# Optimization experiments

Measured on AMD Instinct MI355X. Metric: run time of the kernel, lower is better.

Reference implementation:

```python
"""Hybrid YOCO-style decoder trunk: Hawk/Griffin RG-LRU layers followed by forgetting-attention (FoX) layers that share one K/V.

Inputs:  x (BATCH, SEQ, D_MODEL) float32 residual stream plus all parameters (see setup_inputs).
Output:  (BATCH, SEQ, D_MODEL) residual stream after DEPTH layers, meta tokens removed.

Per layer (single mixer sub-layer, Mamba-style widened branch):
  h = RMSNorm(x); [u | g] = h @ W_in; y = mixer(u); x = x + (y * silu(g)) @ W_out
Layers 0..DEPTH//2-1: mixer A = causal depthwise conv(4) + RG-LRU scan.
Layers DEPTH//2..DEPTH-1: mixer B = forgetting attention with QK-norm; keys, values and
forget gates are produced once from RMSNorm(stream after the last A layer) and shared.
"""
import jax, jax.numpy as jnp
from jax import lax

D_MODEL = 1024
BATCH = 8
SEQ = 2048
DEPTH = 4

N_META = 16
N_A_LAYERS = DEPTH // 2
N_B_LAYERS = DEPTH - N_A_LAYERS
LRU_WIDTH = D_MODEL
LRU_BLOCKS = 4
LRU_BLOCK = LRU_WIDTH // LRU_BLOCKS
CONV_WIDTH = 4
LRU_C = 8.0
ATTN_HEADS = 8
HEAD_DIM = 128
ATTN_WIDTH = ATTN_HEADS * HEAD_DIM
Q_BLOCK = 128
EPS = 1e-6


def rms_norm(x, g):
    xf = x.astype(jnp.float32)
    return xf * lax.rsqrt(jnp.mean(xf * xf, axis=-1, keepdims=True) + EPS) * g.astype(jnp.float32)


def causal_depthwise_conv(u, w, b):
    T = u.shape[1]
    up = jnp.pad(u, ((0, 0), (CONV_WIDTH - 1, 0), (0, 0)))
    out = b.astype(jnp.float32)
    for k in range(CONV_WIDTH):
        out = out + up[:, k:k + T] * w[k]
    return out


def block_diag_linear(u, w, b):
    B, T, _ = u.shape
    ub = u.reshape(B, T, LRU_BLOCKS, LRU_BLOCK)
    return jnp.einsum('btni,nij->btnj', ub, w).reshape(B, T, LRU_WIDTH) + b


def rg_lru(u, w_r, b_r, w_i, b_i, lam):
    r = jax.nn.sigmoid(block_diag_linear(u, w_r, b_r))
    i = jax.nn.sigmoid(block_diag_linear(u, w_i, b_i))
    log_a = -LRU_C * r * jax.nn.softplus(-lam.astype(jnp.float32))
    a = jnp.exp(log_a)
    mult = jnp.sqrt(-jnp.expm1(2.0 * log_a))
    bterm = mult * i * u

    def combine(left, right):
        a1, b1 = left
        a2, b2 = right
        return a1 * a2, a2 * b1 + b2

    _, h = lax.associative_scan(combine, (a, bterm), axis=1)
    return h


def recurrent_layer(x, g, w_in, conv_w, conv_b, w_r, b_r, w_i, b_i, lam, w_out):
    h = rms_norm(x, g)
    ug = h @ w_in
    u, gate = ug[..., :LRU_WIDTH], ug[..., LRU_WIDTH:]
    u = causal_depthwise_conv(u, conv_w, conv_b)
    y = rg_lru(u, w_r, b_r, w_i, b_i, lam)
    return (y * jax.nn.silu(gate)) @ w_out


def shared_kv(x, g_kv, w_kv, b_f, g_k):
    B, T, _ = x.shape
    h = rms_norm(x, g_kv)
    kvf = h @ w_kv
    k = kvf[..., :ATTN_WIDTH].reshape(B, T, ATTN_HEADS, HEAD_DIM)
    v = kvf[..., ATTN_WIDTH:2 * ATTN_WIDTH].reshape(B, T, ATTN_HEADS, HEAD_DIM)
    f_logit = kvf[..., 2 * ATTN_WIDTH:] + b_f
    k = rms_norm(k, g_k)
    cum = jnp.cumsum(jax.nn.log_sigmoid(f_logit.astype(jnp.float32)), axis=1)
    return (k.transpose(0, 2, 1, 3), v.astype(jnp.float32).transpose(0, 2, 1, 3), cum.transpose(0, 2, 1))


def forgetting_attention(q, k, v, cum):
    T = q.shape[2]
    scale = HEAD_DIM ** -0.5
    neg = jnp.finfo(jnp.float32).min
    bounds = [(0, N_META)] + [(s, min(s + Q_BLOCK, T)) for s in range(N_META, T, Q_BLOCK)]
    outs = []
    for s0, s1 in bounds:
        qb = q[:, :, s0:s1]
        kb = k[:, :, :s1]
        vb = v[:, :, :s1]
        logits = (jnp.einsum('bhqd,bhkd->bhqk', qb, kb) * scale
                  + cum[:, :, s0:s1, None] - cum[:, :, None, :s1])
        mask = jnp.arange(s0, s1)[:, None] >= jnp.arange(s1)[None, :]
        p = jax.nn.softmax(jnp.where(mask, logits, neg), axis=-1)
        outs.append(jnp.einsum('bhqk,bhkd->bhqd', p, vb))
    return jnp.concatenate(outs, axis=2)


def attention_layer(x, g, w_in, g_q, w_out, k, v, cum):
    B, T, _ = x.shape
    h = rms_norm(x, g)
    qg = h @ w_in
    q, gate = qg[..., :ATTN_WIDTH], qg[..., ATTN_WIDTH:]
    q = rms_norm(q.reshape(B, T, ATTN_HEADS, HEAD_DIM), g_q).transpose(0, 2, 1, 3)
    o = forgetting_attention(q, k, v, cum)
    o = o.transpose(0, 2, 1, 3).reshape(B, T, ATTN_WIDTH)
    return (o * jax.nn.silu(gate)) @ w_out


def setup_inputs(seed: int = 0) -> dict:
    key = jax.random.key(seed)
    ks = jax.random.split(key, 24)
    nA, nB = N_A_LAYERS, N_B_LAYERS
    f32 = jnp.float32

    def nrm(k, shape, scale):
        return jax.random.normal(k, shape, f32) * scale

    a8 = jax.random.uniform(ks[10], (nA, LRU_WIDTH), f32, 0.9, 0.999)
    a = a8 ** (1.0 / LRU_C)
    lam = jnp.log(a) - jnp.log1p(-a)
    b_f = jnp.linspace(1.0, 5.0, ATTN_HEADS, dtype=f32) + nrm(ks[14], (ATTN_HEADS,), 0.1)
    return {
        "x": nrm(ks[0], (BATCH, SEQ, D_MODEL), 1.0),
        "meta_tokens": nrm(ks[1], (N_META, D_MODEL), 1.0),
        "a_norm": 1.0 + nrm(ks[2], (nA, D_MODEL), 0.02),
        "a_w_in": nrm(ks[3], (nA, D_MODEL, 2 * LRU_WIDTH), D_MODEL ** -0.5),
        "a_conv_w": nrm(ks[4], (nA, CONV_WIDTH, LRU_WIDTH), CONV_WIDTH ** -0.5),
        "a_conv_b": nrm(ks[5], (nA, LRU_WIDTH), 0.01),
        "a_w_r": nrm(ks[6], (nA, LRU_BLOCKS, LRU_BLOCK, LRU_BLOCK), LRU_BLOCK ** -0.5),
        "a_b_r": nrm(ks[7], (nA, LRU_WIDTH), 0.01),
        "a_w_i": nrm(ks[8], (nA, LRU_BLOCKS, LRU_BLOCK, LRU_BLOCK), LRU_BLOCK ** -0.5),
        "a_b_i": nrm(ks[9], (nA, LRU_WIDTH), 0.01),
        "a_lambda": lam,
        "a_w_out": nrm(ks[11], (nA, LRU_WIDTH, D_MODEL), LRU_WIDTH ** -0.5),
        "kv_norm": 1.0 + nrm(ks[12], (D_MODEL,), 0.02),
        "w_kv": nrm(ks[13], (D_MODEL, 2 * ATTN_WIDTH + ATTN_HEADS), D_MODEL ** -0.5),
        "b_f": b_f,
        "k_norm": 1.0 + nrm(ks[15], (HEAD_DIM,), 0.02),
        "b_norm": 1.0 + nrm(ks[16], (nB, D_MODEL), 0.02),
        "b_w_in": nrm(ks[17], (nB, D_MODEL, 2 * ATTN_WIDTH), D_MODEL ** -0.5),
        "q_norm": 1.0 + nrm(ks[18], (nB, HEAD_DIM), 0.02),
        "b_w_out": nrm(ks[19], (nB, ATTN_WIDTH, D_MODEL), ATTN_WIDTH ** -0.5),
    }


def reference(x, meta_tokens, a_norm, a_w_in, a_conv_w, a_conv_b, a_w_r, a_b_r, a_w_i, a_b_i,
              a_lambda, a_w_out, kv_norm, w_kv, b_f, k_norm, b_norm, b_w_in, q_norm, b_w_out):
    B = x.shape[0]
    meta = jnp.broadcast_to(meta_tokens[None].astype(x.dtype), (B, N_META, D_MODEL))
    h = jnp.concatenate([meta, x], axis=1)
    k = v = cum = None
    for l in range(DEPTH):
        if l < N_A_LAYERS:
            out = recurrent_layer(h, a_norm[l], a_w_in[l], a_conv_w[l], a_conv_b[l], a_w_r[l],
                                  a_b_r[l], a_w_i[l], a_b_i[l], a_lambda[l], a_w_out[l])
        else:
            if l == N_A_LAYERS:
                k, v, cum = shared_kv(h, kv_norm, w_kv, b_f, k_norm)
            j = l - N_A_LAYERS
            out = attention_layer(h, b_norm[j], b_w_in[j], q_norm[j], b_w_out[j], k, v, cum)
        h = h + out.astype(h.dtype)
    return h[:, N_META:]
```

## Files before the change

kernel.hip:

```cpp
#include <hip/hip_runtime.h>
#include <hip/hip_bf16.h>
#include <cstdio>
#include <cstdint>

#define GAS __attribute__((address_space(1)))
#define LAS __attribute__((address_space(3)))
typedef unsigned short bf16_t;
typedef short bf16x8 __attribute__((ext_vector_type(8)));
typedef float f32x4 __attribute__((ext_vector_type(4)));
typedef float f32x2 __attribute__((ext_vector_type(2)));
typedef unsigned u32x4 __attribute__((ext_vector_type(4)));
typedef unsigned u32x2 __attribute__((ext_vector_type(2)));
typedef GAS unsigned gu32;

constexpr int NB = 8, SEQ = 2048, DM = 1024, NMETA = 16, TP = 2112, MPOS = 48, RPOS = 64, MROWS = NB * SEQ;
constexpr int NH = 8, HD = 128;
constexpr float EPS = 1e-6f;
constexpr float SCALE = 0.08838834764831845f;
constexpr int NWAVES = 8, NTHREADS = 512;
constexpr int NPHASES = 13;

#ifndef GEMM_FAST
#define GEMM_FAST 1
#endif
#ifndef ATTN_FAST
#define ATTN_FAST 1
#endif
#ifndef SCAN_FAST
#define SCAN_FAST 1
#endif
#ifndef PROBE_PHASE
#define PROBE_PHASE (-1)
#define PROBE_REP 1
#endif
#define NREP(k) ((k) == PROBE_PHASE ? PROBE_REP : 1)
#ifndef PANEL_SYNC
#define PANEL_SYNC 1
#endif
#ifndef MK_PER_PHASE
#define MK_PER_PHASE 0
#endif

constexpr size_t MiB = 1u << 20;
constexpr size_t WS_CTL = 0, CTL_ZERO_BYTES = 1 * MiB;
constexpr int CW_PANEL = 10240, CW_METAF = 13312;
constexpr int CW_TMO = 0, CW_CODE = 1, CW_BAR = 4096, CW_Q = 8192;
constexpr size_t CTL_SS = 65536;
constexpr size_t CTL_SSM = CTL_SS + 4 * MROWS * 4;
static_assert(CTL_SSM + 4 * 16 * 4 <= CTL_ZERO_BYTES, "ctl");
constexpr size_t WS_WA = 2 * MiB;
constexpr size_t WA_STRIDE = 7 * MiB, WA_WR = 4 * MiB, WA_WI = 4 * MiB + 512 * 1024, WA_WOUT = 5 * MiB;
constexpr size_t WS_WKVQ = 16 * MiB;
constexpr size_t WS_WINB1 = 24 * MiB;
constexpr size_t WS_WOUTB = 28 * MiB;
constexpr size_t WS_WF = 32 * MiB;
constexpr size_t WS_XFM = 32 * MiB + 65536;
constexpr size_t WS_LS = 33 * MiB;
constexpr size_t ACT_BYTES = (size_t)NB * TP * DM * 2;
constexpr size_t WS_XB = 34 * MiB, WS_U = 67 * MiB, WS_G = 100 * MiB, WS_YG = 133 * MiB, WS_K = 166 * MiB, WS_V = 199 * MiB, WS_END = 232 * MiB;
static_assert(ACT_BYTES == 33 * MiB, "act");

constexpr int RING_BYTES = 131072;
constexpr int EPI_OFF = RING_BYTES, EPI_BYTES = 8192;
constexpr int LDSCTL_OFF = EPI_OFF + EPI_BYTES, MISC_OFF = LDSCTL_OFF + 320;
constexpr int LDS_BYTES = 147456;
static_assert(MISC_OFF + 128 <= LDS_BYTES, "lds");

#define RLX_AGENT __ATOMIC_RELAXED, __HIP_MEMORY_SCOPE_AGENT
#define LDS_WAIT() asm volatile("s_waitcnt lgkmcnt(0)" ::: "memory")
__device__ __forceinline__ unsigned f2bf(float f) { unsigned u = __builtin_bit_cast(unsigned, f); return (u + 0x7fffu + ((u >> 16) & 1u)) >> 16; }
__device__ __forceinline__ unsigned pk2(float lo, float hi) { return f2bf(lo) | (f2bf(hi) << 16); }
__device__ __forceinline__ float bflo(unsigned w) { return __uint_as_float(w << 16); }
__device__ __forceinline__ float bfhi(unsigned w) { return __uint_as_float(w & 0xffff0000u); }
__device__ __forceinline__ float bf2f(bf16_t h) { return __uint_as_float((unsigned)h << 16); }
__device__ __forceinline__ float wave_sum(float v) {
#pragma unroll
    for (int o = 1; o < 64; o <<= 1) v += __shfl_xor(v, o);
    return v;
}
__device__ __forceinline__ float half_sum(float v) {
#pragma unroll
    for (int o = 1; o < 32; o <<= 1) v += __shfl_xor(v, o);
    return v;
}
__device__ __forceinline__ int opaque_tid_(int wv64) { unsigned m = ~0u; asm volatile("" : "+s"(m), "+s"(wv64)); return wv64 + (int)__builtin_amdgcn_mbcnt_hi(m, __builtin_amdgcn_mbcnt_lo(m, 0u)); }
#define opaque_tid() opaque_tid_(wv64_)
__device__ __forceinline__ int opaque_bid() { int b = blockIdx.x; asm volatile("" : "+s"(b)); return b; }
__device__ __forceinline__ float sigmoidf_(float x) { return __builtin_amdgcn_rcpf(1.0f + __builtin_amdgcn_exp2f(-1.4426950408889634f * x)); }
__device__ __forceinline__ int prow(int m) { return (m >> 11) * TP + RPOS + (m & 2047); }

#define XB_TMO      128
#define XB_XCNT(j)  (256  + 64 * (j))
#define XB_XSUB(j)  (1280 + 64 * (j))
#define XB_XGEN(j)  (2304 + 64 * (j))
#define XB_TOP      3328
#define XB_TOPGEN   3392
#define XCD_BAR_WORDS 3456
#define XB_SPIN_CAP (1u << 22)
__device__ __forceinline__ unsigned xb_ld(unsigned* p)              { return __hip_atomic_load(p, __ATOMIC_RELAXED, __HIP_MEMORY_SCOPE_AGENT); }
__device__ __forceinline__ unsigned xb_add(unsigned* p, unsigned v) { return __hip_atomic_fetch_add(p, v, __ATOMIC_RELAXED, __HIP_MEMORY_SCOPE_AGENT); }
__device__ __forceinline__ unsigned xb_xcc_id() { return (unsigned)__builtin_amdgcn_s_getreg((3 << 11) | 20) & 0xFu; }
#define XB_SPIN(cond, bar) do { unsigned _sp = 0; while (cond) { __builtin_amdgcn_s_sleep(1); \
    if ((++_sp & 255u) == 0u) { if (xb_ld(&(bar)[XB_TMO])) break; if (_sp > XB_SPIN_CAP) { atomicAdd(&(bar)[XB_TMO], 1u); break; } } } } while (0)
struct XcdBarrier { unsigned* bar; unsigned x; volatile LAS unsigned* st; };
__device__ __forceinline__ XcdBarrier xcd_barrier_post(unsigned* bar, volatile LAS unsigned* st, bool leader) {
    XcdBarrier b; b.bar = bar; b.x = xb_xcc_id(); b.st = st;
    if (leader) (void)xb_add(&bar[XB_XCNT(b.x)], 1u);
    return b;
}
__device__ __forceinline__ void xcd_barrier_complete(unsigned* bar, unsigned x, unsigned& nloc, unsigned& nx) {
    const unsigned G = gridDim.x * gridDim.y * gridDim.z;
    unsigned sum, cnt, mine, sp = 0u;
    for (;;) {
        sum = 0u; cnt = 0u; mine = 0u;
#pragma unroll
        for (unsigned j = 0; j < 16; ++j) { const unsigned c = xb_ld(&bar[XB_XCNT(j)]); sum += c; cnt += (c > 0u) ? 1u : 0u; mine = (j == x) ? c : mine; }
        if (sum == G) break;
        __builtin_amdgcn_s_sleep(1);
        if ((++sp & 255u) == 0u) { if (xb_ld(&bar[XB_TMO])) break; if (sp > XB_SPIN_CAP) { atomicAdd(&bar[XB_TMO], 1u); break; } }
    }
    nloc = mine > 0u ? mine : 1u; nx = cnt > 0u ? cnt : 1u;
}
__device__ __forceinline__ void xcd_barrier(const XcdBarrier& b, bool leader) {
    asm volatile("s_waitcnt vmcnt(0)" ::: "memory");
    __syncthreads();
    if (leader) {
        unsigned* bar = b.bar;
        __builtin_amdgcn_s_waitcnt(0);
        unsigned nloc = b.st[0], nx = b.st[1];
        if (nloc == 0u) { xcd_barrier_complete(bar, b.x, nloc, nx); b.st[0] = nloc; b.st[1] = nx; }
        const unsigned old = xb_add(&bar[XB_XSUB(b.x)], 1u);
        const unsigned gen = old / nloc;
        if (old + 1u == (gen + 1u) * nloc) {
            __builtin_amdgcn_fence(__ATOMIC_RELEASE, "agent");
            asm volatile("s_waitcnt vmcnt(0)" ::: "memory");
            const unsigned og = xb_add(&bar[XB_TOP], 1u);
            const unsigned tg = og / nx;
            __builtin_amdgcn_fence(__ATOMIC_ACQUIRE, "agent");
            if (og + 1u == (tg + 1u) * nx) xb_add(&bar[XB_TOPGEN], 1u);
            else XB_SPIN(xb_ld(&bar[XB_TOPGEN]) == tg, bar);
            xb_add(&bar[XB_XGEN(b.x)], 1u);
            asm volatile("s_waitcnt vmcnt(0)" ::: "memory");
        } else {
            __builtin_amdgcn_fence(__ATOMIC_ACQUIRE, "agent");
            XB_SPIN(xb_ld(&bar[XB_XGEN(b.x)]) == gen, bar);
            asm volatile("s_waitcnt vmcnt(0)" ::: "memory");
        }
    }
    __syncthreads();
}

struct Args { const float* in[20]; float* out; unsigned char* ws; int ph_lo, ph_hi; };
enum { I_X = 0, I_META, I_ANORM, I_AWIN, I_ACONVW, I_ACONVB, I_AWR, I_ABR, I_AWI, I_ABI, I_ALAM, I_AWOUT, I_KVNORM, I_WKV, I_BF, I_KNORM, I_BNORM, I_BWIN, I_QNORM, I_BWOUT };

__device__ __forceinline__ void wait_counter(unsigned* cnt, unsigned need, unsigned* tmo, bool leader) {
    if (leader) {
        __builtin_amdgcn_fence(__ATOMIC_ACQUIRE, "agent");
        unsigned sp = 0;
        while (__hip_atomic_load(cnt, __ATOMIC_RELAXED, __HIP_MEMORY_SCOPE_AGENT) < need) {
            __builtin_amdgcn_s_sleep(1);
            if ((++sp & 255u) == 0u) { if (__hip_atomic_load(tmo, __ATOMIC_RELAXED, __HIP_MEMORY_SCOPE_AGENT)) break; if (sp > (1u << 22)) { atomicAdd(tmo, 1u); break; } }
        }
        asm volatile("s_waitcnt vmcnt(0)" ::: "memory");
    }
    __syncthreads();
}
struct EpiInA {
    const float* ss; const float* ssm; bf16_t* U; bf16_t* G;
    template <bool META> __device__ __forceinline__ void run(int row, int grp, int l32, f32x4 v) const {
        const float s = META ? ssm[row] : ss[row];
        const float rs = 1.0f / sqrtf(s * (1.0f / DM) + EPS);
        v = v * rs;
        int col = grp * 128 + 4 * l32;
        bf16_t* dst = (col < DM) ? U : G; col &= (DM - 1);
        u32x2 w; w.x = pk2(v[0], v[1]); w.y = pk2(v[2], v[3]);
        if (META) {
#pragma unroll
            for (int b = 0; b < NB; ++b) *(u32x2*)(dst + ((size_t)(b * TP + MPOS + row)) * DM + col) = w;
        } else *(u32x2*)(dst + (size_t)prow(row) * DM + col) = w;
    }
};
struct EpiOut {
    const float* base; float* out; float* xfm; bf16_t* XB; float* ssn; float* ssmn; int mode;
    template <bool META> __device__ __forceinline__ void run(int row, int grp, int l32, f32x4 v) const {
        const int col = grp * 128 + 4 * l32;
        const size_t pr = META ? (size_t)(MPOS + row) : (size_t)prow(row);
        f32x4 b;
        if (META) b = *(const f32x4*)(xfm + (size_t)row * DM + col);
        else if (mode == 0) b = *(const f32x4*)(base + (size_t)row * DM + col);
        else { const u32x2 w = *(const u32x2*)(XB + pr * DM + col); b = (f32x4){bflo(w.x), bfhi(w.x), bflo(w.y), bfhi(w.y)}; }
        const f32x4 x = b + v;
        if (META) *(f32x4*)(xfm + (size_t)row * DM + col) = x;
        if (mode == 2) { if (!META) *(f32x4*)(out + (size_t)row * DM + col) = x; }
        else {
            u32x2 w; w.x = pk2(x[0], x[1]); w.y = pk2(x[2], x[3]);
            if (META) __hip_atomic_store((unsigned long long*)(XB + pr * DM + col), ((unsigned long long)w.y << 32) | w.x, __ATOMIC_RELAXED, __HIP_MEMORY_SCOPE_AGENT);
            else *(u32x2*)(XB + pr * DM + col) = w;
            float q = (x[0] * x[0] + x[1] * x[1]) + (x[2] * x[2] + x[3] * x[3]);
            q = half_sum(q);
            if (l32 == 0) atomicAdd(META ? (ssmn + row) : (ssn + row), q);
        }
    }
};
struct EpiQKV {
    const float* ss; const float* ssm; const float* knorm; const float* qnorm; unsigned char* ws; int kind_off;
    template <bool META> __device__ __forceinline__ void run(int row, int grp, int l32, f32x4 v) const {
        const float s = META ? ssm[row] : ss[row];
        const float rs = 1.0f / sqrtf(s * (1.0f / DM) + EPS);
        v = v * rs;
        const int kind = kind_off + (grp >> 3), head = grp & 7;
        if (kind == 0 || kind == 2) {
            float q = (v[0] * v[0] + v[1] * v[1]) + (v[2] * v[2] + v[3] * v[3]);
            q = half_sum(q);
            const float inv = 1.0f / sqrtf(q * (1.0f / HD) + EPS);
            const f32x4 g = *(const f32x4*)((kind == 0 ? knorm : qnorm) + 4 * l32);
            v = v * inv * g;
        }
        if (kind == 3) {
#pragma unroll
            for (int i = 0; i < 4; ++i) v[i] = v[i] * sigmoidf_(v[i]);
        }
        const size_t boff = kind == 0 ? WS_K : (kind == 1 ? WS_V : (kind == 2 ? WS_U : WS_G));
        bf16_t* dst = (bf16_t*)(ws + boff);
        const int col = head * HD + 4 * l32;
        u32x2 w; w.x = pk2(v[0], v[1]); w.y = pk2(v[2], v[3]);
        if (META) {
#pragma unroll
            for (int b = 0; b < NB; ++b) *(u32x2*)(dst + ((size_t)(b * TP + MPOS + row)) * DM + col) = w;
        } else *(u32x2*)(dst + (size_t)prow(row) * DM + col) = w;
    }
};

template <class Epi>
__device__ __forceinline__ void naive_gemm_phase(LAS unsigned char* lds, const bf16_t* A, const bf16_t* Bt, int N, const Epi& E, int wv64_) {
    LAS float* As = (LAS float*)lds;
    LAS float* Bs = As + 32 * 33;
    const int tid = opaque_tid(), ty = tid >> 5, tx = tid & 31;
    const int ntn = N / 128, ntiles = (MROWS / 32) * ntn;
    for (int tile = blockIdx.x; tile < ntiles; tile += gridDim.x) {
        const int tm = tile / ntn, tn = tile % ntn;
        float acc[2][4];
#pragma unroll
        for (int i = 0; i < 2; ++i)
#pragma unroll
            for (int j = 0; j < 4; ++j) acc[i][j] = 0.f;
        const int ar = tid >> 4, ac = (tid & 15) * 2;
        const int bn = tid >> 2, bc = (tid & 3) * 8;
        const bf16_t* ap = A + (size_t)prow(tm * 32 + ar) * DM + ac;
        const bf16_t* bp = Bt + (size_t)(tn * 128 + bn) * DM + bc;
        for (int k0 = 0; k0 < DM; k0 += 32) {
            const unsigned aw = *(const unsigned*)(ap + k0);
            const u32x4 bw = *(const u32x4*)(bp + k0);
            __syncthreads();
            As[ar * 33 + ac] = bflo(aw); As[ar * 33 + ac + 1] = bfhi(aw);
            Bs[bn * 33 + bc + 0] = bflo(bw.x); Bs[bn * 33 + bc + 1] = bfhi(bw.x); Bs[bn * 33 + bc + 2] = bflo(bw.y); Bs[bn * 33 + bc + 3] = bfhi(bw.y);
            Bs[bn * 33 + bc + 4] = bflo(bw.z); Bs[bn * 33 + bc + 5] = bfhi(bw.z); Bs[bn * 33 + bc + 6] = bflo(bw.w); Bs[bn * 33 + bc + 7] = bfhi(bw.w);
            __syncthreads();
#pragma unroll 8
            for (int kk = 0; kk < 32; ++kk) {
                const float a0 = As[(2 * ty) * 33 + kk], a1 = As[(2 * ty + 1) * 33 + kk];
#pragma unroll
                for (int j = 0; j < 4; ++j) { const float b = Bs[(4 * tx + j) * 33 + kk]; acc[0][j] += a0 * b; acc[1][j] += a1 * b; }
            }
        }
#pragma unroll
        for (int i = 0; i < 2; ++i) E.template run<false>(tm * 32 + 2 * ty + i, tn, tx, (f32x4){acc[i][0], acc[i][1], acc[i][2], acc[i][3]});
    }
}

namespace pg8 {
constexpr int BM = 256, BK = 64, HALF = 128, HTB = HALF * BK * 2, STAGE_BYTES = 8 * HTB, NXCD = 8, WGM = 8;
__host__ __device__ __forceinline__ int lds_byte(int r, int c) { const int st = (r >> 4) * 2 + (c >> 5), rr = r & 15, cc = c & 31, ob = rr * 64 + cc * 2; return st * 1024 + (ob ^ (((ob >> 9) & 1) << 5)); }
__host__ __device__ __forceinline__ void stage_rc(int b, int& R, int& C) { const int st = b / 1024, sb = b % 1024, swz = sb ^ (((sb >> 9) & 1) << 5); R = (st >> 1) * 16 + swz / 64; C = (st & 1) * 32 + (swz % 64) / 2; }
__host__ __device__ __forceinline__ int perm32(int rho) { const int n = rho >> 4, i = rho & 15; return 8 * (i >> 2) + 4 * n + (i & 3); }
struct Unit { int pm, pn; };
struct Gemm { const bf16_t* A; const bf16_t* Bt; int M, N, K; };
struct StaticOrder {
    int nM, nN, nwg, G, c;
    __host__ __device__ void init(int M, int N, int G_, int c_) { nM = M / BM; nN = N / BM; nwg = nM * nN; G = G_; c = c_; }
    __host__ __device__ bool next(int i, Unit& u) const {
        const long L = (long)i * G + c; if (L >= nwg) return false;
        int wgid = (int)L; { const int q = nwg / NXCD, r = nwg % NXCD, xcd = wgid % NXCD, off = wgid / NXCD; wgid = (xcd < r ? xcd * (q + 1) : r * (q + 1) + (xcd - r) * q) + off; }
        const int nig = WGM * nN, gid = wgid / nig, fm = gid * WGM, gsz = (nM - fm) < WGM ? (nM - fm) : WGM;
        u.pm = fm + ((wgid % nig) % gsz); u.pn = (wgid % nig) / gsz; return true;
    }
    __device__ __forceinline__ void a_ready(const Unit&) const {}
    __device__ __forceinline__ void done(const Unit&) const {}
};
__device__ __forceinline__ unsigned cvt_pk_bf16(float lo, float hi) { unsigned r; asm volatile("v_cvt_pk_bf16_f32 %0, %1, %2" : "=v"(r) : "v"(lo), "v"(hi)); return r; }
__device__ __forceinline__ __amdgpu_buffer_rsrc_t act_rsrc(void* base) { return __builtin_amdgcn_make_buffer_rsrc(base, (short)0, (int)ACT_BYTES, 0x00020000); }
__device__ __forceinline__ void store16_wt(__amdgpu_buffer_rsrc_t rs, size_t byte_off, u32x4 w) { __builtin_amdgcn_raw_buffer_store_b128(w, rs, (unsigned)byte_off, 0, 16); }
__device__ __forceinline__ size_t a_tile_bytes(int pm, int K) { return (size_t)prow(pm * BM) * (size_t)K * 2; }

template <class Epi, class Sched, bool ALIGN_EPI = false, bool SP2 = false>
__device__ __forceinline__ void gemm_phase(LAS unsigned char* lds, const Gemm g, const Sched& S, const Epi& E, int wv64_) {
    const int tid = opaque_tid(), wid = __builtin_amdgcn_readfirstlane(tid >> 6), lane = tid & 63, wr = wid >> 2, wc = wid & 3, fr = lane & 15, fq = lane >> 4;
    const int K = g.K, nt = K / BK;
    unsigned voffA[2], voffB[2];
#pragma unroll
    for (int i = 0; i < 2; ++i) { int R, C; stage_rc(tid * 16 + i * 8192, R, C); const int Rb = Epi::PERM ? ((R & ~31) + perm32(R & 31)) : R;
        voffA[i] = (unsigned)(R * K + C) * 2u; voffB[i] = (unsigned)(Rb * K + C) * 2u; }
    const size_t kstep = (size_t)(BK * 2);
    const size_t hstep = (size_t)HALF * K * 2;
    const size_t tstep = 2 * hstep;
    const unsigned ldsw = (unsigned)wid * 1024u;
    const int aoff = lds_byte(wr * 64 + fr, fq * 8), boff = lds_byte(wc * 32 + fr, fq * 8);
#define PG8_SA(b, h) (((b) * 2 + (h)) * HTB)
#define PG8_SB(b, h) ((4 + (b) * 2 + (h)) * HTB)
#define PG8_STAGE(bufoff, gbase, voff) do { _Pragma("unroll") for (int _i = 0; _i < 2; ++_i) \
        __builtin_amdgcn_global_load_lds((const unsigned*)((const char*)(gbase) + (voff)[_i]), (LAS unsigned*)(lds + (bufoff) + ldsw + _i * 8192), 16, 0, 0); } while (0)
#define PG8_LDA(dst, b, h) do { _Pragma("unroll") for (int m = 0; m < 4; ++m) _Pragma("unroll") for (int k = 0; k < 2; ++k) dst[m][k] = *(const LAS bf16x8*)(lds + PG8_SA(b, h) + aoff + m * 2048 + k * 1024); } while (0)
#define PG8_LDB(dst, b, h) do { _Pragma("unroll") for (int n = 0; n < 2; ++n) _Pragma("unroll") for (int k = 0; k < 2; ++k) dst[n][k] = *(const LAS bf16x8*)(lds + PG8_SB(b, h) + boff + n * 2048 + k * 1024); } while (0)
#define PG8_MMA(ai, bj, At, Bt) do { __builtin_amdgcn_s_setprio(1); _Pragma("unroll") for (int m = 0; m < 4; ++m) _Pragma("unroll") for (int n = 0; n < 2; ++n) _Pragma("unroll") for (int k = 0; k < 2; ++k) \
        acc[ai][bj][m][n] = __builtin_amdgcn_mfma_f32_16x16x32_bf16(Bt[n][k], At[m][k], acc[ai][bj][m][n], 0, 0, 0); __builtin_amdgcn_s_setprio(0); } while (0)
#define PG8_WAIT_V(n) asm volatile("s_waitcnt vmcnt(" #n ")" ::: "memory")
#define PG8_WAIT_L(n) asm volatile("s_waitcnt lgkmcnt(" #n ")" ::: "memory")
#define PG8_BAR __builtin_amdgcn_s_barrier()
#define PG8_SCHED __builtin_amdgcn_sched_barrier(0)
    Unit cur, nxt; int ui = 0;
    if (!S.next(0, cur)) return;
    f32x4 acc[2][2][4][2];
#pragma unroll
    for (int a = 0; a < 2; ++a)
#pragma unroll
        for (int b = 0; b < 2; ++b)
#pragma unroll
            for (int m = 0; m < 4; ++m)
#pragma unroll
                for (int n = 0; n < 2; ++n) acc[a][b][m][n] = (f32x4){0.f, 0.f, 0.f, 0.f};
    bf16x8 At[4][2], B0[2][2], B1[2][2];
    const char* cA = (const char*)g.A + a_tile_bytes(cur.pm, K); const char* cB = (const char*)g.Bt + (size_t)cur.pn * tstep;
    S.a_ready(cur);
    if constexpr (SP2) {
        PG8_STAGE(PG8_SB(0, 0), cB, voffB); PG8_STAGE(PG8_SB(0, 1), cB + hstep, voffB); PG8_STAGE(PG8_SA(0, 0), cA, voffA); PG8_STAGE(PG8_SA(0, 1), cA + hstep, voffA);
        if (wr == 1) PG8_BAR;
        PG8_WAIT_V(2); PG8_BAR;
        PG8_STAGE(PG8_SB(1, 0), cB + kstep, voffB); PG8_STAGE(PG8_SA(1, 0), cA + kstep, voffA); PG8_STAGE(PG8_SB(1, 1), cB + hstep + kstep, voffB);
        PG8_WAIT_V(6); PG8_BAR;
    } else {
        PG8_STAGE(PG8_SB(0, 0), cB, voffB); PG8_STAGE(PG8_SA(0, 0), cA, voffA); PG8_STAGE(PG8_SB(0, 1), cB + hstep, voffB); PG8_STAGE(PG8_SA(0, 1), cA + hstep, voffA);
        if (wr == 1) PG8_BAR;
        PG8_WAIT_V(4); PG8_BAR;
        PG8_STAGE(PG8_SB(1, 0), cB + kstep, voffB); PG8_STAGE(PG8_SA(1, 0), cA + kstep, voffA); PG8_STAGE(PG8_SB(1, 1), cB + hstep + kstep, voffB);
        PG8_WAIT_V(6); PG8_BAR;
    }
    for (;;) {
        const bool has_next = S.next(ui + 1, nxt);
        const char* nA = has_next ? (const char*)g.A + a_tile_bytes(nxt.pm, K) : cA; const char* nB = has_next ? (const char*)g.Bt + (size_t)nxt.pn * tstep : cB;
        for (int t = 0; t < nt; t += 2) {
            const bool last = (t == nt - 2);
            const char* a1 = cA + (size_t)(t + 1) * kstep;
            const char* a2 = last ? nA : cA + (size_t)(t + 2) * kstep; const char* b2 = last ? nB : cB + (size_t)(t + 2) * kstep;
            const char* a3 = a2 + kstep; const char* b3 = b2 + kstep;
            if (last && has_next) S.a_ready(nxt);
            if constexpr (SP2) {
            PG8_LDB(B0, 0, 0); PG8_LDB(B1, 0, 1); PG8_SCHED; PG8_LDA(At, 0, 0); PG8_STAGE(PG8_SA(1, 1), a1 + hstep, voffA);
            PG8_WAIT_V(8); PG8_WAIT_L(0); PG8_BAR; PG8_MMA(0, 0, At, B0); PG8_MMA(0, 1, At, B1); PG8_BAR; PG8_SCHED;
            PG8_LDA(At, 0, 1); PG8_STAGE(PG8_SB(0, 0), b2, voffB); PG8_STAGE(PG8_SB(0, 1), b2 + hstep, voffB); PG8_STAGE(PG8_SA(0, 0), a2, voffA);
            PG8_WAIT_V(8); PG8_WAIT_L(0); PG8_BAR; PG8_MMA(1, 0, At, B0); PG8_MMA(1, 1, At, B1); PG8_BAR; PG8_SCHED;
            PG8_LDB(B0, 1, 0); PG8_LDB(B1, 1, 1); PG8_SCHED; PG8_LDA(At, 1, 0); PG8_STAGE(PG8_SA(0, 1), a2 + hstep, voffA);
            PG8_WAIT_V(8); PG8_WAIT_L(0); PG8_BAR; PG8_MMA(0, 0, At, B0); PG8_MMA(0, 1, At, B1); PG8_BAR; PG8_SCHED;
            PG8_LDA(At, 1, 1); PG8_STAGE(PG8_SB(1, 0), b3, voffB); PG8_STAGE(PG8_SB(1, 1), b3 + hstep, voffB); PG8_STAGE(PG8_SA(1, 0), a3, voffA);
            PG8_WAIT_V(8); PG8_WAIT_L(0); PG8_BAR; PG8_MMA(1, 0, At, B0); PG8_MMA(1, 1, At, B1); PG8_BAR; PG8_SCHED;
            } else {
            PG8_LDB(B0, 0, 0); PG8_SCHED; PG8_LDA(At, 0, 0); PG8_STAGE(PG8_SA(1, 1), a1 + hstep, voffA);
            PG8_WAIT_L(8); PG8_BAR; PG8_WAIT_L(0); PG8_MMA(0, 0, At, B0); PG8_BAR; PG8_SCHED;
            PG8_LDB(B1, 0, 1); PG8_STAGE(PG8_SB(0, 0), b2, voffB);
            PG8_BAR; PG8_WAIT_L(0); PG8_MMA(0, 1, At, B1); PG8_BAR;
            PG8_LDA(At, 0, 1); PG8_STAGE(PG8_SA(0, 0), a2, voffA);
            PG8_BAR; PG8_WAIT_L(0); PG8_MMA(1, 0, At, B0); PG8_BAR; PG8_SCHED;
            PG8_STAGE(PG8_SB(0, 1), b2 + hstep, voffB);
            PG8_WAIT_V(6); PG8_BAR; PG8_MMA(1, 1, At, B1); PG8_BAR;
            PG8_LDB(B0, 1, 0); PG8_SCHED; PG8_LDA(At, 1, 0); PG8_STAGE(PG8_SA(0, 1), a2 + hstep, voffA);
            PG8_WAIT_L(8); PG8_BAR; PG8_WAIT_L(0); PG8_MMA(0, 0, At, B0); PG8_BAR; PG8_SCHED;
            PG8_LDB(B1, 1, 1); PG8_STAGE(PG8_SB(1, 0), b3, voffB);
            PG8_BAR; PG8_WAIT_L(0); PG8_MMA(0, 1, At, B1); PG8_BAR;
            PG8_LDA(At, 1, 1); PG8_STAGE(PG8_SA(1, 0), a3, voffA);
            PG8_BAR; PG8_WAIT_L(0); PG8_MMA(1, 0, At, B0); PG8_BAR; PG8_SCHED;
            PG8_STAGE(PG8_SB(1, 1), b3 + hstep, voffB);
            PG8_WAIT_V(6); PG8_BAR; PG8_MMA(1, 1, At, B1); PG8_BAR;
            }
        }
        if constexpr (ALIGN_EPI) { if (wr == 0) PG8_BAR; }
        E(acc, cur, wr, wc, fr, fq); S.done(cur);
        if (!has_next) break;
#pragma unroll
        for (int a = 0; a < 2; ++a)
#pragma unroll
            for (int b = 0; b < 2; ++b)
#pragma unroll
                for (int m = 0; m < 4; ++m)
#pragma unroll
                    for (int n = 0; n < 2; ++n) acc[a][b][m][n] = (f32x4){0.f, 0.f, 0.f, 0.f};
        cur = nxt; cA = nA; cB = nB; ++ui;
        if constexpr (ALIGN_EPI) { if (wr == 1) PG8_BAR; }
    }
    PG8_WAIT_V(0);
    if constexpr (!ALIGN_EPI) { if (wr == 0) PG8_BAR; }
    PG8_BAR;
#undef PG8_SA
#undef PG8_SB
#undef PG8_STAGE
#undef PG8_LDA
#undef PG8_LDB
#undef PG8_MMA
#undef PG8_WAIT_V
#undef PG8_WAIT_L
#undef PG8_BAR
#undef PG8_SCHED
}

struct FastInA {
    static constexpr bool PERM = true;
    const float* ss; unsigned char* ws;
    __device__ __forceinline__ void operator()(const f32x4 (&acc)[2][2][4][2], const Unit& u, int wr, int wc, int fr, int fq) const {
        const int r0 = u.pm * BM + wr * 64 + fr;
        const size_t pr0 = (size_t)prow(u.pm * BM) + wr * 64 + fr;
        bf16_t* dst = (bf16_t*)(ws + (u.pn < 4 ? WS_U : WS_G));
        const int col0 = (u.pn & 3) * BM + wc * 32 + 8 * fq;
        float ssv[2][4];
#pragma unroll
        for (int ai = 0; ai < 2; ++ai)
#pragma unroll
            for (int m = 0; m < 4; ++m) ssv[ai][m] = ss[r0 + ai * HALF + m * 16];
        asm volatile("" ::: "memory");
#pragma unroll
        for (int ai = 0; ai < 2; ++ai)
#pragma unroll
            for (int m = 0; m < 4; ++m) {
                const float rs = __builtin_amdgcn_rsqf(ssv[ai][m] * (1.0f / DM) + EPS);
                bf16_t* rowp = dst + (pr0 + ai * HALF + m * 16) * DM + col0;
#pragma unroll
                for (int bj = 0; bj < 2; ++bj) { const f32x4 v0 = acc[ai][bj][m][0] * rs, v1 = acc[ai][bj][m][1] * rs;
                    u32x4 w; w.x = cvt_pk_bf16(v0[0], v0[1]); w.y = cvt_pk_bf16(v0[2], v0[3]); w.z = cvt_pk_bf16(v1[0], v1[1]); w.w = cvt_pk_bf16(v1[2], v1[3]);
                    *(u32x4*)(rowp + bj * HALF) = w; }
            }
    }
};
struct FastOut {
    static constexpr bool PERM = true;
    const float* base; float* out; bf16_t* XB; float* ssn; int mode;
    template <int MODE> __device__ __forceinline__ float piece(const f32x4 b0, const f32x4 b1, const f32x4 a0, const f32x4 a1, size_t off, size_t xb_byte, const __amdgpu_buffer_rsrc_t xbr) const {
        const f32x4 x0 = b0 + a0, x1 = b1 + a1;
        if constexpr (MODE == 2) { *(f32x4*)(out + off) = x0; *(f32x4*)(out + off + 4) = x1; return 0.f; }
        else {
            u32x4 w; w.x = cvt_pk_bf16(x0[0], x0[1]); w.y = cvt_pk_bf16(x0[2], x0[3]); w.z = cvt_pk_bf16(x1[0], x1[1]); w.w = cvt_pk_bf16(x1[2], x1[3]);
            store16_wt(xbr, xb_byte, w);
            return (x0[0] * x0[0] + x0[1] * x0[1]) + (x0[2] * x0[2] + x0[3] * x0[3]) + (x1[0] * x1[0] + x1[1] * x1[1]) + (x1[2] * x1[2] + x1[3] * x1[3]);
        }
    }
    template <int MODE> __device__ __forceinline__ void run(const f32x4 (&acc)[2][2][4][2], const Unit& u, int wr, int wc, int fr, int fq) const {
        const int r0 = u.pm * BM + wr * 64 + fr;
        const size_t pr0 = (size_t)prow(u.pm * BM) + wr * 64 + fr;
        const int col0 = u.pn * BM + wc * 32 + 8 * fq;
        const __amdgpu_buffer_rsrc_t xbr = act_rsrc(XB);
        if constexpr (MODE != 0) {
            u32x4 res[2][4][2];
#pragma unroll
            for (int ai = 0; ai < 2; ++ai)
#pragma unroll
                for (int m = 0; m < 4; ++m)
#pragma unroll
                    for (int bj = 0; bj < 2; ++bj) res[ai][m][bj] = *(const u32x4*)(XB + (pr0 + ai * HALF + m * 16) * DM + col0 + bj * HALF);
            asm volatile("" ::: "memory");
#pragma unroll
            for (int ai = 0; ai < 2; ++ai)
#pragma unroll
                for (int m = 0; m < 4; ++m) {
                    const int r = r0 + ai * HALF + m * 16;
                    float q = 0.f;
#pragma unroll
                    for (int bj = 0; bj < 2; ++bj) { const u32x4 w = res[ai][m][bj];
                        q += piece<MODE>((f32x4){bflo(w.x), bfhi(w.x), bflo(w.y), bfhi(w.y)}, (f32x4){bflo(w.z), bfhi(w.z), bflo(w.w), bfhi(w.w)}, acc[ai][bj][m][0], acc[ai][bj][m][1],
                                         (size_t)r * DM + col0 + bj * HALF, ((pr0 + ai * HALF + m * 16) * DM + col0 + bj * HALF) * 2, xbr); }
                    if constexpr (MODE != 2) { q += __shfl_xor(q, 16); q += __shfl_xor(q, 32); if (fq == 0) atomicAdd(ssn + r, q); }
                }
        } else {
            f32x4 rbuf[2][2][2][2];
#define FO_LOAD(slot, ai, mp) do { _Pragma("unroll") for (int mm_ = 0; mm_ < 2; ++mm_) _Pragma("unroll") for (int bj_ = 0; bj_ < 2; ++bj_) { \
                const size_t off_ = (size_t)(r0 + (ai) * HALF + (2 * (mp) + mm_) * 16) * DM + col0 + bj_ * HALF; \
                rbuf[slot][mm_][bj_][0] = *(const f32x4*)(base + off_); rbuf[slot][mm_][bj_][1] = *(const f32x4*)(base + off_ + 4); } } while (0)
#define FO_PROC(slot, ai, mp) do { _Pragma("unroll") for (int mm_ = 0; mm_ < 2; ++mm_) { const int m_ = 2 * (mp) + mm_; const int r_ = r0 + (ai) * HALF + m_ * 16; float q_ = 0.f; \
                _Pragma("unroll") for (int bj_ = 0; bj_ < 2; ++bj_) q_ += piece<0>(rbuf[slot][mm_][bj_][0], rbuf[slot][mm_][bj_][1], acc[ai][bj_][m_][0], acc[ai][bj_][m_][1], \
                    (size_t)r_ * DM + col0 + bj_ * HALF, ((pr0 + (ai) * HALF + m_ * 16) * DM + col0 + bj_ * HALF) * 2, xbr); \
                q_ += __shfl_xor(q_, 16); q_ += __shfl_xor(q_, 32); if (fq == 0) atomicAdd(ssn + r_, q_); } } while (0)
#define FO_CB() asm volatile("" ::: "memory")
            FO_LOAD(0, 0, 0); FO_LOAD(1, 0, 1); FO_CB();
            FO_PROC(0, 0, 0); FO_CB(); FO_LOAD(0, 1, 0); FO_CB();
            FO_PROC(1, 0, 1); FO_CB(); FO_LOAD(1, 1, 1); FO_CB();
            FO_PROC(0, 1, 0); FO_CB();
            FO_PROC(1, 1, 1);
#undef FO_LOAD
#undef FO_PROC
#undef FO_CB
        }
    }
    __device__ __forceinline__ void operator()(const f32x4 (&acc)[2][2][4][2], const Unit& u, int wr, int wc, int fr, int fq) const {
        if (mode == 0) run<0>(acc, u, wr, wc, fr, fq); else if (mode == 1) run<1>(acc, u, wr, wc, fr, fq); else run<2>(acc, u, wr, wc, fr, fq);
    }
};
struct NullEpi {
    static constexpr bool PERM = true;
    __device__ __forceinline__ void operator()(const f32x4 (&acc)[2][2][4][2], const Unit&, int, int, int, int) const {
#pragma unroll
        for (int ai = 0; ai < 2; ++ai)
#pragma unroll
            for (int bj = 0; bj < 2; ++bj)
#pragma unroll
                for (int m = 0; m < 4; ++m) { asm volatile("" :: "v"(acc[ai][bj][m][0]), "v"(acc[ai][bj][m][1])); }
    }
};
struct FastQKV {
    static constexpr bool PERM = true;
    const float* ss; const float* knorm; const float* qnorm; unsigned char* ws; LAS float* P; int kind_off;
    __device__ __forceinline__ void operator()(const f32x4 (&acc)[2][2][4][2], const Unit& u, int wr, int wc, int fr, int fq) const {
        const int kind = kind_off + (u.pn >> 2);
        const int r0 = u.pm * BM + wr * 64 + fr;
        const size_t pr0 = (size_t)prow(u.pm * BM) + wr * 64 + fr;
        const size_t boff = kind == 0 ? WS_K : (kind == 1 ? WS_V : (kind == 2 ? WS_U : WS_G));
        bf16_t* dst = (bf16_t*)(ws + boff);
        const int col0 = (u.pn & 3) * BM + wc * 32 + 8 * fq;
        const bool nrm = (kind == 0 || kind == 2);
        f32x4 g0 = (f32x4){1.f, 1.f, 1.f, 1.f}, g1 = g0;
        float ssv[2][4];
#pragma unroll
        for (int ai = 0; ai < 2; ++ai)
#pragma unroll
            for (int m = 0; m < 4; ++m) ssv[ai][m] = ss[r0 + ai * HALF + m * 16];
        if (nrm) {
            const float* gp = (kind == 0 ? knorm : qnorm) + wc * 32 + 8 * fq;
            g0 = *(const f32x4*)gp; g1 = *(const f32x4*)(gp + 4);
#pragma unroll
            for (int ai = 0; ai < 2; ++ai)
#pragma unroll
                for (int m = 0; m < 4; ++m) {
                    const float rs2 = __builtin_amdgcn_rcpf(ssv[ai][m] * (1.0f / DM) + EPS);
#pragma unroll
                    for (int bj = 0; bj < 2; ++bj) { const f32x4 a0 = acc[ai][bj][m][0], a1 = acc[ai][bj][m][1];
                        float q = (a0[0] * a0[0] + a0[1] * a0[1]) + (a0[2] * a0[2] + a0[3] * a0[3]) + (a1[0] * a1[0] + a1[1] * a1[1]) + (a1[2] * a1[2] + a1[3] * a1[3]);
                        q += __shfl_xor(q, 16); q += __shfl_xor(q, 32);
                        if (fq == 0) P[((ai * HALF + wr * 64 + m * 16 + fr) * 2 + bj) * 4 + wc] = q * rs2; }
                }
            asm volatile("s_waitcnt lgkmcnt(0)" ::: "memory"); __builtin_amdgcn_s_barrier(); asm volatile("" ::: "memory");
        }
        asm volatile("" ::: "memory");
#pragma unroll
        for (int ai = 0; ai < 2; ++ai)
#pragma unroll
            for (int m = 0; m < 4; ++m) {
                const float rs = __builtin_amdgcn_rsqf(ssv[ai][m] * (1.0f / DM) + EPS);
                bf16_t* rowp = dst + (pr0 + ai * HALF + m * 16) * DM + col0;
#pragma unroll
                for (int bj = 0; bj < 2; ++bj) {
                    float sc = rs;
                    if (nrm) { const f32x4 p4 = *(const LAS f32x4*)(P + ((ai * HALF + wr * 64 + m * 16 + fr) * 2 + bj) * 4);
                        sc = rs * __builtin_amdgcn_rsqf(((p4[0] + p4[1]) + (p4[2] + p4[3])) * (1.0f / HD) + EPS); }
                    f32x4 v0 = acc[ai][bj][m][0] * sc * g0, v1 = acc[ai][bj][m][1] * sc * g1;
                    if (kind == 3) {
#pragma unroll
                        for (int i = 0; i < 4; ++i) { v0[i] = v0[i] * sigmoidf_(v0[i]); v1[i] = v1[i] * sigmoidf_(v1[i]); } }
                    u32x4 w; w.x = cvt_pk_bf16(v0[0], v0[1]); w.y = cvt_pk_bf16(v0[2], v0[3]); w.z = cvt_pk_bf16(v1[0], v1[1]); w.w = cvt_pk_bf16(v1[2], v1[3]);
                    *(u32x4*)(rowp + bj * HALF) = w; }
            }
    }
};
}

template <class Epi>
__device__ __forceinline__ void meta_gemm_job(LAS unsigned char* lds, const bf16_t* A16, const bf16_t* Bt, int grp, const Epi& E, int wv64_) {
    const int tid = opaque_tid(), lane = tid & 63, w = __builtin_amdgcn_readfirstlane(tid >> 6);
    const int fr = lane & 15, fq = lane >> 4;
    f32x4 acc[8];
#pragma unroll
    for (int f = 0; f < 8; ++f) acc[f] = (f32x4){0.f, 0.f, 0.f, 0.f};
    {
        bf16x8 af[4], bfr[4][8];
#pragma unroll
        for (int ks = 0; ks < 4; ++ks) {
            const int k = 128 * w + 32 * ks + 8 * fq;
            af[ks] = *(const bf16x8*)(A16 + (size_t)fr * DM + k);
#pragma unroll
            for (int f = 0; f < 8; ++f) bfr[ks][f] = *(const bf16x8*)(Bt + (size_t)(grp * 128 + 16 * f + fr) * DM + k);
        }
#pragma unroll
        for (int ks = 0; ks < 4; ++ks) { asm volatile("" : "+v"(af[ks]) :: "memory");
#pragma unroll
            for (int f = 0; f < 8; ++f) asm volatile("" : "+v"(bfr[ks][f]) :: "memory"); }
#pragma unroll
        for (int ks = 0; ks < 4; ++ks)
#pragma unroll
            for (int f = 0; f < 8; ++f) acc[f] = __builtin_amdgcn_mfma_f32_16x16x32_bf16(af[ks], bfr[ks][f], acc[f], 0, 0, 0);
    }
    LAS float* P = (LAS float*)lds;
    __syncthreads();
#pragma unroll
    for (int f = 0; f < 8; ++f)
#pragma unroll
        for (int r = 0; r < 4; ++r) P[(w * 16 + 4 * fq + r) * 128 + 16 * f + fr] = acc[f][r];
    __syncthreads();
    const int row = tid >> 5, l32 = tid & 31;
    f32x4 v = (f32x4){0.f, 0.f, 0.f, 0.f};
#pragma unroll
    for (int ww = 0; ww < 8; ++ww) v += *(const LAS f32x4*)(P + (ww * 16 + row) * 128 + 4 * l32);
    __syncthreads();
    E.template run<true>(row, grp, l32, v);
}

__device__ __forceinline__ void prep_transpose_item(const float* W, int ldw, int col0, const float* g, int K, bf16_t* WT, int row_off, LAS float* scr, int kb, int nb, int lane) {
    const int k0 = 64 * kb, n0 = 32 * nb;
    f32x4 xv[8]; float gs[8];
#pragma unroll
    for (int i = 0; i < 8; ++i) { const int kk = 8 * i + (lane >> 3), n4 = 4 * (lane & 7);
        xv[i] = *(const f32x4*)(W + (size_t)(k0 + kk) * ldw + col0 + n0 + n4); gs[i] = g ? g[k0 + kk] : 1.0f; }
#pragma unroll
    for (int i = 0; i < 8; ++i) asm volatile("" : "+v"(xv[i]), "+v"(gs[i]) :: "memory");
#pragma unroll
    for (int i = 0; i < 8; ++i) { const int kk = 8 * i + (lane >> 3), n4 = 4 * (lane & 7);
        const f32x4 x = xv[i] * gs[i];
        scr[kk * 33 + n4] = x[0]; scr[kk * 33 + n4 + 1] = x[1]; scr[kk * 33 + n4 + 2] = x[2]; scr[kk * 33 + n4 + 3] = x[3]; }
    LDS_WAIT(); asm volatile("" ::: "memory");
    const int c = lane & 7;
#pragma unroll
    for (int j = 0; j < 4; ++j) { const int n = (lane >> 3) + 8 * j; const LAS float* s = scr + (8 * c) * 33 + n;
        u32x4 o; o.x = pk2(s[0 * 33], s[1 * 33]); o.y = pk2(s[2 * 33], s[3 * 33]); o.z = pk2(s[4 * 33], s[5 * 33]); o.w = pk2(s[6 * 33], s[7 * 33]);
        *(u32x4*)(WT + (size_t)(row_off + n0 + n) * K + k0 + 8 * c) = o; }
    LDS_WAIT(); asm volatile("" ::: "memory");
}
__device__ __forceinline__ float row_to_bf16(const float* xrow, bf16_t* orow, float* fcopy, int lane) {
    const f32x4* xr = (const f32x4*)xrow + lane;
    f32x4 v[4]; float s = 0.f;
#pragma unroll
    for (int j = 0; j < 4; ++j) { v[j] = xr[64 * j]; s += (v[j][0] * v[j][0] + v[j][1] * v[j][1]) + (v[j][2] * v[j][2] + v[j][3] * v[j][3]); }
    u32x2* o8 = (u32x2*)orow + lane;
#pragma unroll
    for (int j = 0; j < 4; ++j) { u32x2 w; w.x = pk2(v[j][0], v[j][1]); w.y = pk2(v[j][2], v[j][3]); o8[64 * j] = w; }
    if (fcopy) {
#pragma unroll
        for (int j = 0; j < 4; ++j) ((f32x4*)fcopy + lane)[64 * j] = v[j];
    }
    return wave_sum(s);
}
__device__ __forceinline__ void prep_phase(LAS unsigned char* lds, const Args& a, int wv64_) {
    const int tid = opaque_tid(), lane = tid & 63, wave = __builtin_amdgcn_readfirstlane(tid >> 6);
    const int gw = blockIdx.x * NWAVES + wave, NGW = gridDim.x * NWAVES;
    unsigned char* ws = a.ws;
    LAS float* scr = (LAS float*)(lds + wave * 16384);
    constexpr int I_BIG = (DM / 64) * (2048 / 32);
    constexpr int I_SQ = (DM / 64) * (DM / 32);
    constexpr int I_BLK = (256 / 64) * (256 / 32);
    constexpr int PER_A = I_BIG + I_SQ + 8 * I_BLK;
    constexpr int NITEMS = 2 * PER_A + I_BIG   + I_BIG   + I_BIG   + 2 * I_SQ;
    for (int it = gw; it < NITEMS; it += NGW) {
        int r = it;
        if (r < 2 * PER_A) {
            const int l = r / PER_A; r -= l * PER_A;
            unsigned char* wb = ws + WS_WA + (size_t)l * WA_STRIDE;
            if (r < I_BIG) { prep_transpose_item(a.in[I_AWIN] + (size_t)l * DM * 2048, 2048, 0, a.in[I_ANORM] + l * DM, DM, (bf16_t*)wb, 0, scr, r / 64, r % 64, lane); continue; } r -= I_BIG;
            if (r < I_SQ) { prep_transpose_item(a.in[I_AWOUT] + (size_t)l * DM * DM, DM, 0, nullptr, DM, (bf16_t*)(wb + WA_WOUT), 0, scr, r / 32, r % 32, lane); continue; } r -= I_SQ;
            const int which = r / (4 * I_BLK); r -= which * 4 * I_BLK;
            const int n = r / I_BLK; r -= n * I_BLK;
            const float* W = a.in[which ? I_AWI : I_AWR] + ((size_t)(l * 4 + n)) * 65536;
            prep_transpose_item(W, 256, 0, nullptr, 256, (bf16_t*)(wb + (which ? WA_WI : WA_WR)) + (size_t)n * 65536, 0, scr, r / 8, r % 8, lane); continue;
        }
        r -= 2 * PER_A;
        if (r < I_BIG) { prep_transpose_item(a.in[I_WKV], 2056, 0, a.in[I_KVNORM], DM, (bf16_t*)(ws + WS_WKVQ), 0, scr, r / 64, r % 64, lane); continue; } r -= I_BIG;
        if (r < I_BIG) { prep_transpose_item(a.in[I_BWIN], 2048, 0, a.in[I_BNORM], DM, (bf16_t*)(ws + WS_WKVQ), 2048, scr, r / 64, r % 64, lane); continue; } r -= I_BIG;
        if (r < I_BIG) { prep_transpose_item(a.in[I_BWIN] + (size_t)DM * 2048, 2048, 0, a.in[I_BNORM] + DM, DM, (bf16_t*)(ws + WS_WINB1), 0, scr, r / 64, r % 64, lane); continue; } r -= I_BIG;
        const int j = r / I_SQ; r -= j * I_SQ;
        prep_transpose_item(a.in[I_BWOUT] + (size_t)j * DM * DM, DM, 0, nullptr, DM, (bf16_t*)(ws + WS_WOUTB) + (size_t)j * DM * DM, 0, scr, r / 32, r % 32, lane);
    }
    {
        bf16_t* wf = (bf16_t*)(ws + WS_WF);
        for (int i = blockIdx.x * NTHREADS + tid; i < 16 * DM; i += gridDim.x * NTHREADS) {
            const int h = i >> 10, k = i & 1023;
            wf[i] = (bf16_t)(h < 8 ? f2bf(a.in[I_KVNORM][k] * a.in[I_WKV][(size_t)k * 2056 + 2048 + h]) : 0u);
        }
    }
    float* ss0 = (float*)(ws + WS_CTL + CTL_SS);
    float* ssm0 = (float*)(ws + WS_CTL + CTL_SSM);
    bf16_t* XB = (bf16_t*)(ws + WS_XB);
    if (gw < MROWS) {
        f32x4 cur[4], nxt[4];
#pragma unroll
        for (int j = 0; j < 4; ++j) cur[j] = ((const f32x4*)(a.in[I_X] + (size_t)gw * DM) + lane)[64 * j];
        for (int m = gw; m < MROWS; m += NGW) {
            const int mn = (m + NGW < MROWS) ? m + NGW : m;
#pragma unroll
            for (int j = 0; j < 4; ++j) nxt[j] = ((const f32x4*)(a.in[I_X] + (size_t)mn * DM) + lane)[64 * j];
            asm volatile("" ::: "memory");
            float sq = 0.f;
            u32x2* o8 = (u32x2*)(XB + (size_t)prow(m) * DM) + lane;
#pragma unroll
            for (int j = 0; j < 4; ++j) { const f32x4 v = cur[j]; sq += (v[0] * v[0] + v[1] * v[1]) + (v[2] * v[2] + v[3] * v[3]);
                u32x2 w; w.x = pk2(v[0], v[1]); w.y = pk2(v[2], v[3]); o8[64 * j] = w; }
            sq = wave_sum(sq); if (lane == 0) ss0[m] = sq;
            asm volatile("" ::: "memory");
#pragma unroll
            for (int j = 0; j < 4; ++j) cur[j] = nxt[j];
        }
    }
    for (int i = gw; i < NMETA; i += NGW) { const float s = row_to_bf16(a.in[I_META] + (size_t)i * DM, XB + (size_t)(MPOS + i) * DM, (float*)(ws + WS_XFM) + (size_t)i * DM, lane); if (lane == 0) ssm0[i] = s; }
    {
        static_assert(WS_G == WS_U + ACT_BYTES && WS_YG == WS_G + ACT_BYTES && WS_K == WS_YG + ACT_BYTES && WS_V == WS_K + ACT_BYTES, "contiguous activation buffers");
        for (int r = gw; r < 5 * NB * MPOS; r += NGW) {
            const int bi = r / (NB * MPOS), rr = r % (NB * MPOS), b = rr / MPOS, p = rr % MPOS;
            u32x4* o = (u32x4*)((bf16_t*)(ws + WS_U + (size_t)bi * ACT_BYTES) + (size_t)(b * TP + p) * DM) + lane;
            o[0] = (u32x4){0u, 0u, 0u, 0u}; o[64] = (u32x4){0u, 0u, 0u, 0u};
        }
        float* LS = (float*)(ws + WS_LS);
        for (int i = blockIdx.x * NTHREADS + tid; i < NB * NH * MPOS; i += gridDim.x * NTHREADS) LS[(size_t)(i / MPOS) * TP + (i % MPOS)] = 0.f;
    }
}

__device__ __forceinline__ void scan_phase_simple(LAS unsigned char* lds, const Args& a, int layer, int wv64_) {
    const int tid = opaque_tid();
    unsigned char* ws = a.ws;
    const bf16_t* U = (const bf16_t*)(ws + WS_U); const bf16_t* G = (const bf16_t*)(ws + WS_G); bf16_t* YG = (bf16_t*)(ws + WS_YG);
    LAS float* Wl = (LAS float*)lds;
    LAS float* UC = Wl + 256 * 64;
    LAS float* AB = UC + 32 * 257 + 32;
    for (int unit = blockIdx.x; unit < 256; unit += gridDim.x) {
        const int b = unit & 7, j = unit >> 3, ch0 = 32 * j, blk = j >> 3, kc0 = 256 * blk, oc0 = 32 * (j & 7);
        __syncthreads();
        {
            const float* wr = a.in[I_AWR] + ((size_t)(layer * 4 + blk)) * 65536;
            const float* wi = a.in[I_AWI] + ((size_t)(layer * 4 + blk)) * 65536;
            for (int idx = tid; idx < 256 * 64; idx += NTHREADS) { const int k = idx >> 6, c = idx & 63; Wl[idx] = (c < 32 ? wr : wi)[k * 256 + oc0 + (c & 31)]; }
        }
        const int crow = tid >> 5, cch = (tid & 31) * 8;
        float cw[4][8], cb[8];
#pragma unroll
        for (int i = 0; i < 8; ++i) { cb[i] = a.in[I_ACONVB][layer * DM + kc0 + cch + i];
#pragma unroll
            for (int k = 0; k < 4; ++k) cw[k][i] = a.in[I_ACONVW][(size_t)layer * 4 * DM + k * DM + kc0 + cch + i]; }
        const int grow = tid >> 4, gc = (tid & 15) * 2;
        float br[2], bi[2], L8[2];
#pragma unroll
        for (int e = 0; e < 2; ++e) { const int c = layer * DM + ch0 + gc + e; br[e] = a.in[I_ABR][c]; bi[e] = a.in[I_ABI][c];
            const float lam = a.in[I_ALAM][c]; const float sp = (lam < 0.f ? -lam : 0.f) + log1pf(__expf(-fabsf(lam)));
            L8[e] = -8.0f * sp; }
        float hstate = 0.f;
        for (int tile = 0; tile < TP / 32; ++tile) {
            const int r0 = tile * 32;
#pragma unroll
            for (int h2 = 0; h2 < 2; ++h2) {
                const int rr = crow + 16 * h2, p = r0 + rr;
                float acc[8];
#pragma unroll
                for (int i = 0; i < 8; ++i) acc[i] = cb[i];
#pragma unroll
                for (int k = 0; k < 4; ++k) { const int q = p - 3 + k;
                    if (q >= 0) { const u32x4 w = *(const u32x4*)(U + (size_t)(b * TP + q) * DM + kc0 + cch);
                        acc[0] += cw[k][0] * bflo(w.x); acc[1] += cw[k][1] * bfhi(w.x); acc[2] += cw[k][2] * bflo(w.y); acc[3] += cw[k][3] * bfhi(w.y);
                        acc[4] += cw[k][4] * bflo(w.z); acc[5] += cw[k][5] * bfhi(w.z); acc[6] += cw[k][6] * bflo(w.w); acc[7] += cw[k][7] * bfhi(w.w); } }
#pragma unroll
                for (int i = 0; i < 8; ++i) UC[rr * 257 + cch + i] = acc[i];
            }
            __syncthreads();
            {
                const int p = r0 + grow;
                float ar[2] = {0.f, 0.f}, ai[2] = {0.f, 0.f};
#pragma unroll 8
                for (int k = 0; k < 256; ++k) { const float u = UC[grow * 257 + k];
                    ar[0] += u * Wl[k * 64 + gc]; ar[1] += u * Wl[k * 64 + gc + 1]; ai[0] += u * Wl[k * 64 + 32 + gc]; ai[1] += u * Wl[k * 64 + 32 + gc + 1]; }
#pragma unroll
                for (int e = 0; e < 2; ++e) {
                    const float r = sigmoidf_(ar[e] + br[e]), ig = sigmoidf_(ai[e] + bi[e]);
                    const float la = r * L8[e];
                    const float av = __expf(la);
                    const float mult = sqrtf(fmaxf(-expm1f(2.0f * la), 0.f));
                    const float uu = UC[grow * 257 + oc0 + gc + e];
                    float bv = mult * ig * uu; if (p < MPOS) bv = 0.f;
                    AB[grow * 32 + gc + e] = av; AB[1024 + grow * 32 + gc + e] = bv;
                }
            }
            __syncthreads();
            if (tid < 32) {
                for (int rr = 0; rr < 32; ++rr) { hstate = AB[rr * 32 + tid] * hstate + AB[1024 + rr * 32 + tid]; AB[1024 + rr * 32 + tid] = hstate; }
            }
            __syncthreads();
            {
                const int p = r0 + grow;
                const size_t off = (size_t)(b * TP + p) * DM + ch0 + gc;
                const unsigned gw_ = *(const unsigned*)(G + off);
                const float g0 = bflo(gw_), g1 = bfhi(gw_);
                const float y0 = AB[1024 + grow * 32 + gc] * g0 * sigmoidf_(g0), y1 = AB[1024 + grow * 32 + gc + 1] * g1 * sigmoidf_(g1);
                *(unsigned*)(YG + off) = pk2(y0, y1);
            }
        }
    }
}

namespace scanp {
constexpr int AST = 544, A_BYTES = 64 * AST;
constexpr int L_A = 0, L_UF = 2 * A_BYTES, L_CP = L_UF + 2 * 8192, L_DUMP = L_CP + 2048, L_END = L_DUMP + 4096;
static_assert(L_END <= RING_BYTES, "scan LDS");
}
template <int ABL = 0>
__device__ __forceinline__ void scan_phase_fast(LAS unsigned char* lds, const Args& a, int layer, int wv64_) {
    using namespace scanp;
    const int tid = opaque_tid(), lane = tid & 63, wid = __builtin_amdgcn_readfirstlane(tid >> 6);
    const int fr = lane & 15, fq = lane >> 4, rb = wid >> 1, cb = wid & 1;
    unsigned char* ws = a.ws;
    const bf16_t* U = (const bf16_t*)(ws + WS_U); const bf16_t* G = (const bf16_t*)(ws + WS_G); bf16_t* YG = (bf16_t*)(ws + (ABL ? WS_K : WS_YG));
    for (int unit = blockIdx.x; unit < 256; unit += gridDim.x) {
        const int b = unit & 7, j = unit >> 3, ch0 = 32 * j, blk = j >> 3, kc0 = 256 * blk, oc0 = 32 * (j & 7);
        __syncthreads();
        bf16x8 Br[8], Bi[8];
        {
            const bf16_t* WrT = (const bf16_t*)(ws + WS_WA + (size_t)layer * WA_STRIDE + WA_WR) + (size_t)blk * 65536 + (size_t)(oc0 + 16 * cb + fr) * 256 + 8 * fq;
            const bf16_t* WiT = (const bf16_t*)(ws + WS_WA + (size_t)layer * WA_STRIDE + WA_WI) + (size_t)blk * 65536 + (size_t)(oc0 + 16 * cb + fr) * 256 + 8 * fq;
#pragma unroll
            for (int ks = 0; ks < 8; ++ks) { Br[ks] = *(const bf16x8*)(WrT + 32 * ks); Bi[ks] = *(const bf16x8*)(WiT + 32 * ks); }
        }
        const int chl = layer * DM + ch0 + 16 * cb + fr;
        constexpr float LOG2E = 1.4426950408889634f;
        const float nbr = -LOG2E * a.in[I_ABR][chl], nbi = -LOG2E * a.in[I_ABI][chl];
        float L8v; { const float lam = a.in[I_ALAM][chl]; L8v = -8.0f * ((lam < 0.f ? -lam : 0.f) + log1pf(__expf(-fabsf(lam)))); }
        const float L8l = L8v * LOG2E, L8d = 2.0f * L8v;
        const int cc = tid & 31, rg = tid >> 5;
        f32x2 cw2[4][4], cb2[4];
#pragma unroll
        for (int q = 0; q < 4; ++q) { cb2[q] = *(const f32x2*)(a.in[I_ACONVB] + layer * DM + kc0 + 8 * cc + 2 * q);
#pragma unroll
            for (int k = 0; k < 4; ++k) cw2[k][q] = *(const f32x2*)(a.in[I_ACONVW] + (size_t)layer * 4 * DM + k * DM + kc0 + 8 * cc + 2 * q); }
        const bf16_t* ubase = U + (size_t)(b * TP) * DM + kc0 + 8 * cc;
        u32x4 raw[7];
#define SC_LOAD_RAW(tile) do { _Pragma("unroll") for (int i_ = 0; i_ < 7; ++i_) { int p_ = 64 * (tile) + 4 * rg - 3 + i_; p_ = p_ < 0 ? 0 : p_;     \
            if (ABL & 8) { const unsigned z_ = 0x3f803f80u + (unsigned)(p_ + tid); raw[i_] = (u32x4){z_, z_ + 1u, z_ + 2u, z_ + 3u}; } else raw[i_] = *(const u32x4*)(ubase + (size_t)p_ * DM); } } while (0)
#define SC_STAGE(buf) do { f32x2 c_[4][4]; \
            _Pragma("unroll") for (int rr_ = 0; rr_ < 4; ++rr_) _Pragma("unroll") for (int q_ = 0; q_ < 4; ++q_) c_[rr_][q_] = cb2[q_]; \
            _Pragma("unroll") for (int i_ = 0; i_ < 7; ++i_) { f32x2 u_[4]; u_[0] = (f32x2){bflo(raw[i_].x), bfhi(raw[i_].x)}; u_[1] = (f32x2){bflo(raw[i_].y), bfhi(raw[i_].y)}; \
                u_[2] = (f32x2){bflo(raw[i_].z), bfhi(raw[i_].z)}; u_[3] = (f32x2){bflo(raw[i_].w), bfhi(raw[i_].w)}; \
                _Pragma("unroll") for (int k_ = 0; k_ < 4; ++k_) { if (i_ - k_ >= 0 && i_ - k_ < 4 && (!(ABL & 1) || k_ == 3)) { \
                    _Pragma("unroll") for (int q_ = 0; q_ < 4; ++q_) c_[(i_ - k_) & 3][q_] = cw2[k_][q_] * u_[q_] + c_[(i_ - k_) & 3][q_]; } } } \
            _Pragma("unroll") for (int rr_ = 0; rr_ < 4; ++rr_) { \
                u32x4 o_; o_.x = pg8::cvt_pk_bf16(c_[rr_][0].x, c_[rr_][0].y); o_.y = pg8::cvt_pk_bf16(c_[rr_][1].x, c_[rr_][1].y); o_.z = pg8::cvt_pk_bf16(c_[rr_][2].x, c_[rr_][2].y); o_.w = pg8::cvt_pk_bf16(c_[rr_][3].x, c_[rr_][3].y); \
                *(LAS u32x4*)(lds + L_A + (buf) * A_BYTES + (4 * rg + rr_) * AST + 16 * cc) = o_; \
                } } while (0)
        float h = 0.f;
        SC_LOAD_RAW(0); SC_STAGE(0); SC_LOAD_RAW(1);
        __syncthreads();
        for (int t = 0; t < TP / 64; ++t) {
            const int buf = t & 1;
            unsigned pf = 0u;
            if (wid < 4) { int pr_ = 64 * (t + 4) + (tid >> 2); pr_ = pr_ > TP - 1 ? TP - 1 : pr_; pf = *(const unsigned*)(U + (size_t)(b * TP + pr_) * DM + kc0 + 64 * (tid & 3)); }
            if (t + 1 < TP / 64) SC_STAGE(buf ^ 1);
            const int prow0 = 64 * t + 16 * rb + 4 * fq;
            const size_t goff = (size_t)(b * TP + prow0) * DM + ch0 + 16 * cb + fr;
            bf16_t gv[4];
#pragma unroll
            for (int k = 0; k < 4; ++k) { if (ABL & (8 | 64)) { gv[k] = (bf16_t)0x3f80; } else gv[k] = G[goff + (size_t)k * DM]; }
            asm volatile("" ::: "memory");
            { const int tl_ = t + 2 < TP / 64 ? t + 2 : TP / 64 - 1;
              const bf16_t* up_ = ubase + (size_t)(64 * tl_ + 4 * rg - 3) * DM;
#pragma unroll
              for (int i_ = 0; i_ < 7; ++i_) { if (ABL & 8) { const unsigned z_ = 0x3f803f80u + (unsigned)(i_ + tid); raw[i_] = (u32x4){z_, z_ + 1u, z_ + 2u, z_ + 3u}; } else raw[i_] = *(const u32x4*)(up_ + (size_t)i_ * DM); } }
            f32x4 ar = (f32x4){0.f, 0.f, 0.f, 0.f}, ai = ar;
            {
                const LAS unsigned char* ap = lds + L_A + buf * A_BYTES + (16 * rb + fr) * AST + 16 * fq;
                if (ABL & 2) { const bf16x8 af = *(const LAS bf16x8*)ap; ar = (f32x4){(float)af[0], (float)af[1], (float)af[2], (float)af[3]}; ai = (f32x4){(float)Br[0][0], (float)Bi[0][1], (float)Br[7][2], (float)Bi[7][3]}; }
                else
                {
                    f32x4 ar1 = (f32x4){0.f, 0.f, 0.f, 0.f}, ai1 = ar1;
#pragma unroll
                    for (int ks = 0; ks < 8; ks += 2) { const bf16x8 af0 = *(const LAS bf16x8*)(ap + 64 * ks), af1 = *(const LAS bf16x8*)(ap + 64 * ks + 64);
                        ar = __builtin_amdgcn_mfma_f32_16x16x32_bf16(af0, Br[ks], ar, 0, 0, 0);
                        ai = __builtin_amdgcn_mfma_f32_16x16x32_bf16(af0, Bi[ks], ai, 0, 0, 0);
                        ar1 = __builtin_amdgcn_mfma_f32_16x16x32_bf16(af1, Br[ks + 1], ar1, 0, 0, 0);
                        ai1 = __builtin_amdgcn_mfma_f32_16x16x32_bf16(af1, Bi[ks + 1], ai1, 0, 0, 0); }
                    ar += ar1; ai += ai1;
                }
            }
            float av[4], bv[4];
            {
                const LAS bf16_t* uf = (const LAS bf16_t*)(lds + L_A + buf * A_BYTES + (16 * rb + 4 * fq) * AST) + oc0 + 16 * cb + fr;
#pragma unroll
                for (int k = 0; k < 4; ++k) {
                    if (ABL & 4) { av[k] = 0.5f + 1e-3f * ar[k] + nbr * 1e-9f + L8l * 1e-9f + L8d * 1e-9f; bv[k] = ai[k] * bf2f(uf[k * (AST / 2)]) + nbi * 1e-9f; continue; }
                    const float r = __builtin_amdgcn_rcpf(1.0f + __builtin_amdgcn_exp2f(fmaf(ar[k], -LOG2E, nbr)));
                    const float ig = __builtin_amdgcn_rcpf(1.0f + __builtin_amdgcn_exp2f(fmaf(ai[k], -LOG2E, nbi)));
                    const float avk = __builtin_amdgcn_exp2f(r * L8l);
                    const float em = fmaf(-avk, avk, 1.0f);
                    float bvk = __builtin_amdgcn_sqrtf(em) * ig * bf2f(uf[k * (AST / 2)]);
                    bvk = (prow0 + k < MPOS) ? 0.f : bvk;
                    av[k] = avk; bv[k] = bvk;
                }
            }
            const float P0 = av[0], hl0 = bv[0];
            const float P1 = P0 * av[1], hl1 = av[1] * hl0 + bv[1];
            const float P2 = P1 * av[2], hl2 = av[2] * hl1 + bv[2];
            const float P3 = P2 * av[3], hl3 = av[3] * hl2 + bv[3];
            float A = P3, Bc = hl3;
            { const float At = __shfl_up(A, 16), Bt = __shfl_up(Bc, 16); if (fq >= 1) { Bc = A * Bt + Bc; A = A * At; } }
            { const float At = __shfl_up(A, 32), Bt = __shfl_up(Bc, 32); if (fq >= 2) { Bc = A * Bt + Bc; A = A * At; } }
            float Ae = __shfl_up(A, 16), Be = __shfl_up(Bc, 16); if (fq == 0) { Ae = 1.f; Be = 0.f; }
            LAS f32x2* cp = (LAS f32x2*)(lds + L_CP + buf * 1024);
            { LAS f32x2* cw_ = fq == 3 ? cp + (rb * 2 + cb) * 16 + fr : (LAS f32x2*)(lds + L_DUMP + 2048) + lane; *cw_ = (f32x2){A, Bc}; }
            if (!(ABL & 16)) __syncthreads();
            float hin = h, hout = h;
#pragma unroll
            for (int r2 = 0; r2 < 4; ++r2) { const f32x2 c2 = cp[(r2 * 2 + cb) * 16 + fr]; if (r2 < rb) hin = c2.x * hin + c2.y; hout = c2.x * hout + c2.y; }
            const float hs = Ae * hin + Be;
            const float hk[4] = {P0 * hs + hl0, P1 * hs + hl1, P2 * hs + hl2, P3 * hs + hl3};
#pragma unroll
            for (int k = 0; k < 4; ++k) { const float g = bf2f(gv[k]); const float y = hk[k] * g * __builtin_amdgcn_rcpf(1.0f + __builtin_amdgcn_exp2f(-LOG2E * g));
                if (ABL & (8 | 32)) { asm volatile("" :: "v"(y)); } else YG[goff + (size_t)k * DM] = (bf16_t)pg8::cvt_pk_bf16(y, 0.f); }
            h = hout;
            asm volatile("" :: "v"(pf));
        }
#undef SC_LOAD_RAW
#undef SC_STAGE
    }
}

__device__ __forceinline__ void f_job(const bf16_t* Arows, const bf16_t* WfT, const float* ssrow, const float* b_f, float* LS, int b_lo, int b_hi, int pos0, int lane) {
    const int fr = lane & 15, fq = lane >> 4;
    f32x4 acc = (f32x4){0.f, 0.f, 0.f, 0.f};
#pragma unroll
    for (int h = 0; h < 2; ++h) {
        bf16x8 av[16], bv[16];
#pragma unroll
        for (int i = 0; i < 16; ++i) { const int k = 32 * (16 * h + i) + 8 * fq;
            av[i] = *(const bf16x8*)(Arows + (size_t)fr * DM + k); bv[i] = *(const bf16x8*)(WfT + (size_t)fr * DM + k); }
#pragma unroll
        for (int i = 0; i < 16; ++i) asm volatile("" : "+v"(av[i]), "+v"(bv[i]) :: "memory");
#pragma unroll
        for (int i = 0; i < 16; ++i) acc = __builtin_amdgcn_mfma_f32_16x16x32_bf16(av[i], bv[i], acc, 0, 0, 0);
    }
    if (fr < NH) {
        float ssv[4];
#pragma unroll
        for (int r = 0; r < 4; ++r) ssv[r] = ssrow[4 * fq + r];
        const float bfv = b_f[fr];
        asm volatile("" ::: "memory");
#pragma unroll
        for (int r = 0; r < 4; ++r) { const int row = 4 * fq + r;
            const float rs = 1.0f / sqrtf(ssv[r] * (1.0f / DM) + EPS);
            const float z = acc[r] * rs + bfv;
            const float ls = fminf(z, 0.f) - log1pf(__expf(-fabsf(z)));
            for (int b = b_lo; b < b_hi; ++b) LS[(size_t)(b * NH + fr) * TP + pos0 + row] = ls; }
    }
}
__device__ __forceinline__ void f_phase(const Args& a, int wv64_) {
    const int tid = opaque_tid(), lane = tid & 63, wave = __builtin_amdgcn_readfirstlane(tid >> 6);
    unsigned char* ws = a.ws;
    const bf16_t* XB = (const bf16_t*)(ws + WS_XB); const bf16_t* WfT = (const bf16_t*)(ws + WS_WF);
    const float* ss = (const float*)(ws + WS_CTL + CTL_SS) + 2 * MROWS; const float* ssm = (const float*)(ws + WS_CTL + CTL_SSM) + 2 * 16;
    float* LS = (float*)(ws + WS_LS);
    if ((wave & 1) == 0) {
        if (gridDim.x == 256) {
            const int c = blockIdx.x, pm = 8 * (c & 7) + ((c >> 3) & 7);
            const int m0 = pm * 256 + (c >> 6) * 64 + 16 * (wave >> 1), b = m0 >> 11, t0 = m0 & 2047;
            f_job(XB + (size_t)prow(m0) * DM, WfT, ss + m0, a.in[I_BF], LS, b, b + 1, RPOS + t0, lane);
        } else
        for (int job = blockIdx.x * 4 + (wave >> 1); job < MROWS / 16; job += gridDim.x * 4) {
            const int m0 = job * 16, b = m0 >> 11, t0 = m0 & 2047;
            f_job(XB + (size_t)prow(m0) * DM, WfT, ss + m0, a.in[I_BF], LS, b, b + 1, RPOS + t0, lane);
        }
    } else if (blockIdx.x == 0 && wave == 1) {
        f_job(XB + (size_t)MPOS * DM, WfT, ssm, a.in[I_BF], LS, 0, NB, MPOS, lane);
    }
}

__device__ __forceinline__ void attn_phase_naive(const Args& a, int wv64_) {
    const int tid = opaque_tid(), lane = tid & 63, wave = __builtin_amdgcn_readfirstlane(tid >> 6);
    unsigned char* ws = a.ws;
    const bf16_t* Q = (const bf16_t*)(ws + WS_U); const bf16_t* K = (const bf16_t*)(ws + WS_K); const bf16_t* V = (const bf16_t*)(ws + WS_V);
    const bf16_t* G = (const bf16_t*)(ws + WS_G); bf16_t* YG = (bf16_t*)(ws + WS_YG); const float* LS = (const float*)(ws + WS_LS);
    const int gw = blockIdx.x * NWAVES + wave, NGW = gridDim.x * NWAVES;
    const int total = NB * NH * (TP - MPOS);
    for (int idx = gw; idx < total; idx += NGW) {
        const int pi = idx >> 6, bh = idx & 63, p = MPOS + pi, b = bh >> 3, h = bh & 7;
        const size_t qoff = (size_t)(b * TP + p) * DM + h * HD + 2 * lane;
        const unsigned qw = *(const unsigned*)(Q + qoff);
        const float q0 = bflo(qw), q1 = bfhi(qw);
        const float* ls = LS + (size_t)(b * NH + h) * TP;
        float cs = 0.f; for (int s = MPOS + lane; s <= p; s += 64) cs += ls[s];
        const float Cp = wave_sum(cs);
        float m = -1e30f, l = 0.f, o0 = 0.f, o1 = 0.f, c = 0.f;
        const bf16_t* kp = K + (size_t)(b * TP) * DM + h * HD + 2 * lane; const bf16_t* vp = V + (size_t)(b * TP) * DM + h * HD + 2 * lane;
        for (int s = MPOS; s <= p; ++s) {
            c += ls[s];
            const unsigned kw = *(const unsigned*)(kp + (size_t)s * DM);
            const unsigned vw = *(const unsigned*)(vp + (size_t)s * DM);
            const float dot = wave_sum(q0 * bflo(kw) + q1 * bfhi(kw));
            const float logit = dot * SCALE + (Cp - c);
            const float mn = fmaxf(m, logit), al = __expf(m - mn), pe = __expf(logit - mn);
            l = l * al + pe; o0 = o0 * al + pe * bflo(vw); o1 = o1 * al + pe * bfhi(vw); m = mn;
        }
        const float il = 1.0f / l;
        const unsigned gw_ = *(const unsigned*)(G + qoff);
        const float g0 = bflo(gw_), g1 = bfhi(gw_);
        *(unsigned*)(YG + qoff) = pk2(o0 * il * g0, o1 * il * g1);
    }
}

namespace att {
using bf16 = __hip_bfloat16;
typedef short s16x4 __attribute__((ext_vector_type(4)));
typedef float f32x16 __attribute__((ext_vector_type(16)));
constexpr int NW = 8, QBLK = 32, KVBLK = 64, QB = NW * QBLK, D = 128, RS = DM;
constexpr int SHM_V = KVBLK * D * 2, SHM_K = KVBLK * D * 2;
constexpr int NRING = 3;
constexpr int LDS_WS = NRING * (SHM_V + SHM_K);
constexpr int LDS_BIAS = LDS_WS + NW * 64 * 4;
constexpr int LDS_SCAN = LDS_BIAS + 2 * TP * 4;
constexpr int LDS_TOTAL = LDS_SCAN + 64;
static_assert(LDS_TOTAL <= RING_BYTES, "attention LDS");
constexpr float THR = 8.f;
#define KSWZ(row, colB) ((row) * 256 + ((colB) ^ (((row) & 7) << 4)))
#define SBAR() __builtin_amdgcn_sched_barrier(0)
__device__ __forceinline__ int v_st(int k, int c) { const int kk = (k & ~0xC) | ((k & 4) << 1) | ((k & 8) >> 1); return ((kk >> 3) * 4 + (c >> 5)) * 512 + ((kk & 7) * 32 + (c & 31)) * 2; }
__device__ __forceinline__ int v_rd_base(int lane) { return ((lane & 3) << 3) | (((lane >> 2) & 3) << 6) | (((lane >> 4) & 1) << 5) | (((lane >> 5) & 1) << 8); }
constexpr int v_rd_off(int d0, int ks, int half) { return d0 * 512 + ks * 4096 + half * 2048; }
__device__ __forceinline__ int crow(int r, int hi) { return (r & 3) + 8 * (r >> 2) + 4 * hi; }
__device__ __forceinline__ unsigned cvtpk(float lo, float hi) { unsigned r; asm volatile("v_cvt_pk_bf16_f32 %0, %1, %2" : "=v"(r) : "v"(lo), "v"(hi)); return r; }
__device__ __forceinline__ bf16x8 load8(const bf16* p) { return *reinterpret_cast<const bf16x8*>(p); }
__device__ __forceinline__ void mask_tile(f32x16& p0, f32x16& p1, int dq) {
    const float NEG = -__builtin_inff();
#pragma unroll
    for (int r = 0; r < 16; ++r) {
        const int c = (r & 3) + 8 * (r >> 2);
        if (dq - c < 0) p0[r] = NEG;
        if (dq - c - 32 < 0) p1[r] = NEG;
    }
}
__device__ __forceinline__ void partialSM(f32x16& p0, f32x16& p1, float& m_reg, float& mn, float& alpha) {
    constexpr float C2 = 1.4426950408889634f * SCALE;
    mn = m_reg; alpha = 1.f;
    const float mnL = -mn * C2;
    for (int r = 0; r < 16; ++r) p0[r] = fmaf(p0[r], C2, mnL); for (int r = 0; r < 16; ++r) p1[r] = fmaf(p1[r], C2, mnL);
    for (int r = 0; r < 16; ++r) p0[r] = __builtin_amdgcn_exp2f(p0[r]);
}
__device__ __forceinline__ void finishSM(f32x16& p0, f32x16& p1, float alpha, float& l_reg, bf16x8& pa0, bf16x8& pa1, bf16x8& pa2, bf16x8& pa3) {
    for (int r = 0; r < 16; ++r) p1[r] = __builtin_amdgcn_exp2f(p1[r]);
    float ps = 0; for (int r = 0; r < 16; ++r) ps += p0[r]; for (int r = 0; r < 16; ++r) ps += p1[r];
    { auto rr = __builtin_amdgcn_permlane32_swap(__float_as_uint(ps), __float_as_uint(ps), false, false);
      ps = __uint_as_float(rr[0]) + __uint_as_float(rr[1]); }
    l_reg = l_reg * alpha + ps;
#define PK4(P, B_, OUT) do { unsigned a0 = cvtpk(P[B_+0], P[B_+1]), a1 = cvtpk(P[B_+2], P[B_+3]);                          \
        unsigned b0 = cvtpk(P[B_+4], P[B_+5]), b1 = cvtpk(P[B_+6], P[B_+7]);                                             \
        auto r0 = __builtin_amdgcn_permlane32_swap(a0, b0, false, false); auto r1 = __builtin_amdgcn_permlane32_swap(a1, b1, false, false); \
        u32x4 w = {r0[0], r1[0], r0[1], r1[1]}; OUT = *reinterpret_cast<bf16x8*>(&w); } while (0)
    PK4(p0, 0, pa0); PK4(p0, 8, pa1); PK4(p1, 0, pa2); PK4(p1, 8, pa3);
#undef PK4
}
__device__ __forceinline__ void qkt(int kofs, f32x16& p0, f32x16& p1, const char* K_lds, const LAS float* bt, int r32, int hi, const bf16x8* qr) {
#pragma unroll
    for (int g = 0; g < 4; ++g) { const f32x4 b0 = *(const LAS f32x4*)(bt + 8 * g), b1 = *(const LAS f32x4*)(bt + 32 + 8 * g);
#pragma unroll
        for (int i = 0; i < 4; ++i) { p0[4 * g + i] = b0[i]; p1[4 * g + i] = b1[i]; } }
    const char* kb[4];
#pragma unroll
    for (int dd = 0; dd < 4; ++dd) kb[dd] = K_lds + kofs + KSWZ(r32, (dd * 16 + hi * 8) * 2);
#pragma unroll
    for (int d0 = 0; d0 < 8; ++d0) { const char* a = kb[d0 & 3] + (d0 >> 2) * 128;
        bf16x8 b0 = *reinterpret_cast<const bf16x8*>(a);
        bf16x8 b1 = *reinterpret_cast<const bf16x8*>(a + 32 * 256);
        p0 = __builtin_amdgcn_mfma_f32_32x32x16_bf16(b0, qr[d0], p0, 0, 0, 0);
        p1 = __builtin_amdgcn_mfma_f32_32x32x16_bf16(b1, qr[d0], p1, 0, 0, 0); }
}
__device__ __forceinline__ void pv_tile(f32x16* o, int vb0, bf16x8 pa0, bf16x8 pa1, bf16x8 pa2, bf16x8 pa3) {
#define TRRD(dst, off) asm volatile("ds_read_b64_tr_b16 %0, %1 offset:%2" : "=&v"(dst) : "v"(vb0), "i"(off) : "memory")
#define PV_D0(d0) do { s16x4 l0, l1, l2, l3, h0, h1, h2, h3; constexpr int b_ = v_rd_off(d0, 0, 0); \
        TRRD(l0, b_); TRRD(h0, b_ + 2048); TRRD(l1, b_ + 4096); TRRD(h1, b_ + 6144); TRRD(l2, b_ + 8192); TRRD(h2, b_ + 10240); TRRD(l3, b_ + 12288); TRRD(h3, b_ + 14336); \
        asm volatile("s_waitcnt lgkmcnt(0)" ::: "memory"); SBAR();   \
        o[d0] = __builtin_amdgcn_mfma_f32_32x32x16_bf16(pa0, (bf16x8){l0[0], l0[1], l0[2], l0[3], h0[0], h0[1], h0[2], h0[3]}, o[d0], 0, 0, 0);   \
        o[d0] = __builtin_amdgcn_mfma_f32_32x32x16_bf16(pa1, (bf16x8){l1[0], l1[1], l1[2], l1[3], h1[0], h1[1], h1[2], h1[3]}, o[d0], 0, 0, 0);   \
        o[d0] = __builtin_amdgcn_mfma_f32_32x32x16_bf16(pa2, (bf16x8){l2[0], l2[1], l2[2], l2[3], h2[0], h2[1], h2[2], h2[3]}, o[d0], 0, 0, 0);   \
        o[d0] = __builtin_amdgcn_mfma_f32_32x32x16_bf16(pa3, (bf16x8){l3[0], l3[1], l3[2], l3[3], h3[0], h3[1], h3[2], h3[3]}, o[d0], 0, 0, 0); } while (0)
    PV_D0(0); PV_D0(1); PV_D0(2); PV_D0(3);
#undef PV_D0
#undef TRRD
}
struct BlockRef { unsigned char* ws; int g, t, jlo;
    __device__ __forceinline__ int P0() const { return RPOS + (7 - (t >> 3)) * 256; }
    __device__ __forceinline__ size_t koff() const { return (size_t)(g * TP) * DM + (t & 7) * HD; }
    __device__ __forceinline__ size_t qoff() const { return koff() + (size_t)P0() * DM; }
    __device__ __forceinline__ const bf16* Q() const { return (const bf16*)(ws + WS_U) + qoff(); }
    __device__ __forceinline__ const bf16* K() const { return (const bf16*)(ws + WS_K) + koff(); }
    __device__ __forceinline__ const bf16* V() const { return (const bf16*)(ws + WS_V) + koff(); }
    __device__ __forceinline__ const bf16_t* Gt() const { return (const bf16_t*)(ws + WS_G) + qoff(); }
    __device__ __forceinline__ bf16* O() const { return (bf16*)(ws + WS_YG) + qoff(); } };
struct Seam { bf16x8 qr[8]; bf16x8 st_v0, st_v1, st_k0, st_k1; };
#define ROW(p, k0, rr) ((p) + (size_t)((k0) + (rr)) * RS + sc)
#define VMW() asm volatile("s_waitcnt vmcnt(0)" ::: "memory")
#define VMWN(n) asm volatile("s_waitcnt vmcnt(%0)" :: "i"(n) : "memory")
#define SLOAD_H(Kp, Vp, k0) do { S.st_v0 = load8(ROW(Vp, k0, sr)); S.st_v1 = load8(ROW(Vp, k0, 32 + sr));              \
                         S.st_k0 = load8(ROW(Kp, k0, sr)); S.st_k1 = load8(ROW(Kp, k0, 32 + sr)); } while (0)
#define SWRITE_HK(bf) do { *(bf16x8*)(K_lds + (bf) + kws) = S.st_k0; *(bf16x8*)(K_lds + (bf) + kws + 32 * 256) = S.st_k1; } while (0)
#define SWRITE_HV(bf) do { *(bf16x8*)(V_lds + (bf) + vst0) = S.st_v0; *(bf16x8*)(V_lds + (bf) + vst1) = S.st_v1; } while (0)
#define SWRITE_H(bf) do { SWRITE_HV(bf); SWRITE_HK(bf); } while (0)
__device__ __forceinline__ void prime(const BlockRef& cur, char* lds, Seam& S, int wv64_) {
    const int tid = opaque_tid(), wid = __builtin_amdgcn_readfirstlane(tid >> 6), lane = tid & 63, r32 = lane & 31, hi = lane >> 5;
    const int sr = tid >> 4, sc = (tid & 15) * 8, kws = KSWZ(sr, sc * 2); char* K_lds = lds + NRING * SHM_V;
    for (int d0 = 0; d0 < 8; ++d0) S.qr[d0] = load8(cur.Q() + (size_t)(wid * QBLK + r32) * RS + d0 * 16 + hi * 8);
    SLOAD_H(cur.K(), cur.V(), cur.jlo * KVBLK); VMW(); SWRITE_HK(0);
    __syncthreads();
}
__device__ __forceinline__ int make_bias(char* lds, const float* ls, int sel, int P0, int wv64_);
__device__ __forceinline__ int next_ticket(char* lds, unsigned* counter, int wv64_);
__device__ __forceinline__ void block(const BlockRef& cur, BlockRef& nxt, bool& more, unsigned* counter, const float* LSg, const unsigned char* order, int sel,
                                      int skv, char* lds, const LAS float* biasL, float Bqk, Seam& S, int wv64_) {
    const int tid = opaque_tid(), wid = __builtin_amdgcn_readfirstlane(tid >> 6), lane = tid & 63, r32 = lane & 31, hi = lane >> 5;
    const int P0c = cur.P0();
    int j_hi = (P0c + QB - 1) / KVBLK + 1; if (j_hi > skv / KVBLK) j_hi = skv / KVBLK;
    const int jl = cur.jlo, NT = j_hi - jl;
    const int qlo = P0c + wid * QBLK, qm = qlo + r32 - 4 * hi;
    char* V_lds = lds; char* K_lds = lds + NRING * SHM_V;
    float* ws = (float*)(lds + LDS_WS) + wid * 64; float* li_l = ws, * al_l = ws + 32;
    float m_reg = Bqk + biasL[qlo + r32], l_reg = 0; f32x16 o[4] = {};
    const int sr = tid >> 4, sc = (tid & 15) * 8, vst0 = v_st(sr, sc), vst1 = v_st(32 + sr, sc), kws = KSWZ(sr, sc * 2);
    const int vb0 = (int)(uintptr_t)V_lds + v_rd_base(lane);
    const bf16* Kh = cur.K(); const bf16* Vh = cur.V();
    const LAS float* bh_ = biasL + 4 * hi;
#define RESC(a) do { if (__any((a) < 1.f)) { if (hi == 0) al_l[r32] = (a); asm volatile("s_waitcnt lgkmcnt(0)" ::: "memory");              \
                     for (int d_ = 0; d_ < 4; ++d_) for (int r = 0; r < 16; ++r) o[d_][r] *= al_l[crow(r, hi)]; } } while (0)
#define KBASE(t) ((jl + (t)) * KVBLK)
#define MASKT(P0_, P1_, t) do { const int kb_ = KBASE(t); if (kb_ + KVBLK - 1 > qlo) mask_tile(P0_, P1_, qm - kb_); } while (0)
    constexpr int NQL = 8;
#define SEAM_K0() do { VMWN(NQL); SWRITE_HK(0); SBAR(); } while (0)
    f32x16 pA0, pA1, pB0, pB1; float mnA, mnB, alA, alB; bf16x8 pa0, pa1, pa2, pa3;
    int rc = 0, rp = 0, rn = SHM_K;
#define ROT() do { rp = rc; rc = rn; rn = (rn == (NRING - 1) * SHM_K) ? 0 : rn + SHM_K; } while (0)
    SWRITE_HV(0); SBAR();
    if (NT > 1) { SLOAD_H(Kh, Vh, KBASE(1)); }
    SBAR(); qkt(0, pA0, pA1, K_lds, bh_ + KBASE(0), r32, hi, S.qr);
    MASKT(pA0, pA1, 0); partialSM(pA0, pA1, m_reg, mnA, alA);
    if (NT > 1) { VMW(); SWRITE_H(rn); }
    __syncthreads();
#define HALF_STEP(PX0, PX1, mnX, alX, PY0, PY1, alY, t) do { ROT();                                                           \
        SBAR(); qkt(rc, PX0, PX1, K_lds, bh_ + KBASE(t), r32, hi, S.qr);                                                      \
        finishSM(PY0, PY1, alY, l_reg, pa0, pa1, pa2, pa3); SBAR();                                                           \
        if ((t) + 1 < NT) { SLOAD_H(Kh, Vh, KBASE((t) + 1)); SBAR(); }                                                        \
        pv_tile(o, vb0 + rp, pa0, pa1, pa2, pa3); MASKT(PX0, PX1, (t)); partialSM(PX0, PX1, m_reg, mnX, alX);                 \
        if ((t) + 1 < NT) { VMW(); SWRITE_H(rn); }                                                                            \
        __syncthreads(); } while (0)
    for (int t = 1; t + 1 < NT; t += 2) {
        HALF_STEP(pB0, pB1, mnB, alB, pA0, pA1, alA, t);
        HALF_STEP(pA0, pA1, mnA, alA, pB0, pB1, alB, t + 1);
    }
    const bool even = (NT & 1) == 0;
    if (even) { ROT(); SBAR(); qkt(rc, pB0, pB1, K_lds, bh_ + KBASE(NT - 1), r32, hi, S.qr); SBAR(); }
    {
        int t1 = next_ticket(lds, counter, wv64_);
        more = t1 < 64;
        if (more) { t1 = (int)order[t1 & 63]; const int jl_ = make_bias(lds, LSg + (size_t)(t1 & 7) * TP, sel ^ 1, RPOS + (7 - (t1 >> 3)) * 256, wv64_); nxt.ws = cur.ws; nxt.g = cur.g; nxt.t = t1; nxt.jlo = jl_; }
        else nxt = cur;
    }
    SLOAD_H(nxt.K(), nxt.V(), nxt.jlo * KVBLK); SBAR();
    { const bf16* nq_ = nxt.Q() + (size_t)(wid * QBLK + r32) * RS + hi * 8;
#pragma unroll
    for (int d0 = 0; d0 < 8; ++d0) S.qr[d0] = load8(nq_ + d0 * 16); }
    SBAR();
    finishSM(pA0, pA1, alA, l_reg, pa0, pa1, pa2, pa3); SBAR();
    pv_tile(o, vb0 + (even ? rp : rc), pa0, pa1, pa2, pa3);
    if (even) { MASKT(pB0, pB1, NT - 1); partialSM(pB0, pB1, m_reg, mnB, alB); __syncthreads();
        finishSM(pB0, pB1, alB, l_reg, pa0, pa1, pa2, pa3); SBAR(); pv_tile(o, vb0 + rc, pa0, pa1, pa2, pa3); }
    __syncthreads();
#undef ROT
    SBAR(); SEAM_K0();
    if (hi == 0) li_l[r32] = l_reg; asm volatile("s_waitcnt lgkmcnt(0)" ::: "memory");
    float rli[16];
#pragma unroll
    for (int r = 0; r < 16; ++r) rli[r] = __builtin_amdgcn_rcpf(li_l[crow(r, hi)]);
    bf16* Ow = cur.O() + (size_t)(wid * QBLK) * RS; const bf16_t* Gw = cur.Gt() + (size_t)(wid * QBLK) * RS;
    u32x4 gvv[8];
#pragma unroll
    for (int i = 0; i < 8; ++i) gvv[i] = *(const u32x4*)(Gw + (size_t)(4 * i + (lane >> 4)) * RS + (lane & 15) * 8);
    asm volatile("" ::: "memory");
    { LAS unsigned char* stg = (LAS unsigned char*)(wid < 4 ? V_lds + SHM_V + wid * 8192 : K_lds + SHM_K + (wid - 4) * 8192);
#pragma unroll
      for (int r = 0; r < 16; ++r) { const int orow = crow(r, hi);
#pragma unroll
        for (int d0 = 0; d0 < 4; ++d0) { const float v = o[d0][r] * rli[r]; const float vn = __shfl_xor(v, 1);
            if ((r32 & 1) == 0) *(LAS unsigned*)(stg + orow * 256 + (d0 * 32 + r32) * 2) = cvtpk(v, vn); } }
      asm volatile("s_waitcnt lgkmcnt(0)" ::: "memory");
#pragma unroll
      for (int i = 0; i < 8; ++i) { const int row = 4 * i + (lane >> 4), ch = lane & 15;
          const u32x4 ov = *(const LAS u32x4*)(stg + row * 256 + ch * 16);
          const u32x4 gv = gvv[i];
          u32x4 w; w.x = cvtpk(bflo(ov.x) * bflo(gv.x), bfhi(ov.x) * bfhi(gv.x)); w.y = cvtpk(bflo(ov.y) * bflo(gv.y), bfhi(ov.y) * bfhi(gv.y));
          w.z = cvtpk(bflo(ov.z) * bflo(gv.z), bfhi(ov.z) * bfhi(gv.z)); w.w = cvtpk(bflo(ov.w) * bflo(gv.w), bfhi(ov.w) * bfhi(gv.w));
          *(u32x4*)(Ow + (size_t)row * RS + ch * 8) = w; } }
    __syncthreads();
#undef RESC
#undef KBASE
#undef MASKT
#undef SEAM_K0
#undef HALF_STEP
}
#undef ROW
#undef VMW
#undef VMWN
#undef SLOAD_H
#undef SWRITE_HK
#undef SWRITE_HV
#undef SWRITE_H
#undef KSWZ
#undef SBAR
__device__ __forceinline__ int make_bias(char* lds, const float* ls, int sel, int P0, int wv64_) {
    const int tid = opaque_tid(), lane = tid & 63, wid = tid >> 6;
    LAS float* biasL = (LAS float*)((LAS unsigned char*)lds + LDS_BIAS) + sel * TP; LAS float* tot = (LAS float*)((LAS unsigned char*)lds + LDS_SCAN);
    float v[8]; float run = 0.f;
    if (tid < TP / 8) { const f32x4 a0 = *(const f32x4*)(ls + 8 * tid), a1 = *(const f32x4*)(ls + 8 * tid + 4);
        v[0] = a0[0]; v[1] = a0[1]; v[2] = a0[2]; v[3] = a0[3]; v[4] = a1[0]; v[5] = a1[1]; v[6] = a1[2]; v[7] = a1[3]; }
    else {
#pragma unroll
        for (int e = 0; e < 8; ++e) v[e] = 0.f; }
#pragma unroll
    for (int e = 0; e < 8; ++e) { run += v[e]; v[e] = run; }
    float inc = run;
#pragma unroll
    for (int o = 1; o < 64; o <<= 1) { const float t = __uint_as_float(__builtin_amdgcn_ds_bpermute(4 * (lane - o), __float_as_uint(inc))); if (lane >= o) inc += t; }
    if (lane == 63) tot[wid] = inc;
    __syncthreads();
    float base = inc - run;
    for (int w = 0; w < wid; ++w) base += tot[w];
    if (tid < TP / 8) {
#pragma unroll
        for (int e = 0; e < 8; ++e) { const int pos = 8 * tid + e; biasL[pos] = pos < MPOS ? -__builtin_inff() : -(base + v[e]) * (1.0f / SCALE); } }
    __syncthreads();
    if (tid < 64) {
        const int kt = tid < TP / KVBLK ? tid : TP / KVBLK - 1;
        const bool live = (biasL[KVBLK * kt + KVBLK - 1] - biasL[P0]) * (1.4426950408889634f * SCALE) >= -160.0f;
        const unsigned long long m = __ballot(live && tid < TP / KVBLK);
        if (tid == 0) ((LAS int*)tot)[15] = m ? (int)__builtin_ctzll(m) : 0;
    }
    __syncthreads();
    const int jlo = __builtin_amdgcn_readfirstlane(((LAS int*)tot)[15]);
    return jlo;
}
__device__ __forceinline__ int next_ticket(char* lds, unsigned* counter, int wv64_) {
    LAS int* slot = (LAS int*)((LAS unsigned char*)lds + LDS_SCAN) + 14;
    if (opaque_tid() == 0) *slot = (int)__hip_atomic_fetch_add(counter, 1u, __ATOMIC_RELAXED, __HIP_MEMORY_SCOPE_AGENT);
    __syncthreads();
    const int t = __builtin_amdgcn_readfirstlane(*slot);
    __syncthreads();
    return t;
}
}

__device__ __forceinline__ void attn_phase_fast(char* lds, const Args& a, const float* qnorm, int qsel, int wv64_) {
    unsigned char* ws = a.ws;
    const float* LS = (const float*)(ws + WS_LS);
    const int G_ = gridDim.x, bx = blockIdx.x;
    const int vcu = (G_ % 8 == 0) ? (bx % 8) * (G_ / 8) + bx / 8 : bx;
    const LAS float* biasL = (const LAS float*)((LAS unsigned char*)lds + att::LDS_BIAS);
    float Bqk;
    { const int lane = opaque_tid() & 63; float mq = fmaxf(fabsf(qnorm[lane]), fabsf(qnorm[lane + 64])), mk = fmaxf(fabsf(a.in[I_KNORM][lane]), fabsf(a.in[I_KNORM][lane + 64]));
#pragma unroll
      for (int o = 1; o < 64; o <<= 1) { mq = fmaxf(mq, __shfl_xor(mq, o)); mk = fmaxf(mk, __shfl_xor(mk, o)); }
      Bqk = (float)HD * mq * mk * 1.0001f; }
    const int g = bx & 7;
    unsigned* counter = (unsigned*)(ws + WS_CTL) + CW_Q + (qsel * 8 + g) * 64;
    (void)vcu;
#define ATT_REF(R, t_, jlo_) do { R.ws = ws; R.g = g; R.t = (t_); R.jlo = (jlo_); } while (0)
    static constexpr unsigned char UNIT_ORDER[64] = {5, 6, 7, 4, 12, 13, 14, 15, 20, 21, 22, 23, 28, 29, 30, 31, 3, 11, 19, 27, 35, 36, 37, 38, 39, 2, 10, 18, 26, 34, 42, 43, 44, 45, 46, 47, 1, 9, 17, 25, 33, 41, 0, 8, 16, 24, 32, 40, 48, 49, 50, 51, 52, 53, 54, 55, 56, 57, 58, 59, 60, 61, 62, 63};
#define ATT_UNIT(tk) ((int)UNIT_ORDER[(tk) & 63])
    static constexpr unsigned char UNIT_BIN[96] = {9, 0, 50, 45, 49, 54, 42, 48, 51, 44, 47, 60, 46, 43, 62, 36, 53, 58, 37, 34, 255, 39, 18, 255, 35, 26, 255, 19, 1, 255, 3, 25, 255, 38, 2, 255, 27, 41, 255, 11, 33, 255,
        17, 55, 52, 10, 32, 61, 6, 255, 255, 7, 255, 255, 5, 255, 255, 31, 8, 255, 30, 24, 255, 29, 16, 255, 28, 40, 255, 22, 56, 255, 20, 57, 255, 21, 63, 255, 23, 59, 255, 14, 255, 255, 4, 255, 255, 13, 255, 255, 12, 255, 255, 15, 255, 255};
    int t0 = att::next_ticket(lds, counter, wv64_);
    if (t0 < 64) {
        int sel = 0;
        att::BlockRef cur, nxt;
        t0 = ATT_UNIT(t0);
        { const int jl = att::make_bias(lds, LS + (size_t)(g * NH + (t0 & 7)) * TP, sel, RPOS + (7 - (t0 >> 3)) * 256, wv64_); ATT_REF(cur, t0, jl); }
        att::Seam S;
        att::prime(cur, lds, S, wv64_);
        for (;;) {
            bool more = false;
            att::block(cur, nxt, more, counter, LS + (size_t)(g * NH) * TP, UNIT_ORDER, sel, TP, lds, biasL + sel * TP, Bqk, S, wv64_);
            if (!more) break;
            cur = nxt; sel ^= 1;
        }
    }
#undef ATT_REF
#undef ATT_UNIT
}
__device__ __forceinline__ void attn_meta_rows(const Args& a, int wv64_) {
    const int tid = opaque_tid(), lane = tid & 63, wave = __builtin_amdgcn_readfirstlane(tid >> 6);
    if (opaque_bid() >= NMETA) return;
    unsigned char* ws = a.ws;
    const bf16_t* Q = (const bf16_t*)(ws + WS_U); const bf16_t* K = (const bf16_t*)(ws + WS_K); const bf16_t* V = (const bf16_t*)(ws + WS_V);
    const bf16_t* G = (const bf16_t*)(ws + WS_G); bf16_t* YG = (bf16_t*)(ws + WS_YG); const float* LS = (const float*)(ws + WS_LS);
    const int p = MPOS + opaque_bid(), h = wave, np = p - MPOS + 1;
    const size_t qoff = (size_t)p * DM + h * HD + 2 * lane;
    const unsigned qw = *(const unsigned*)(Q + qoff);
    const unsigned gw_ = *(const unsigned*)(G + qoff);
    const float q0 = bflo(qw), q1 = bfhi(qw);
    const float* ls = LS + (size_t)h * TP + MPOS;
    unsigned kw[NMETA], vw[NMETA]; float lsv[NMETA], dot[NMETA];
#pragma unroll
    for (int s = 0; s < NMETA; ++s) { const int sc = s < np ? s : np - 1; const size_t ko = (size_t)(MPOS + sc) * DM + h * HD + 2 * lane;
        kw[s] = *(const unsigned*)(K + ko); vw[s] = *(const unsigned*)(V + ko); lsv[s] = ls[sc]; }
#pragma unroll
    for (int s = 0; s < NMETA; ++s) dot[s] = q0 * bflo(kw[s]) + q1 * bfhi(kw[s]);
#pragma unroll
    for (int o = 1; o < 64; o <<= 1) {
#pragma unroll
        for (int s = 0; s < NMETA; ++s) dot[s] += __shfl_xor(dot[s], o);
    }
    float Cp = 0.f;
#pragma unroll
    for (int s = 0; s < NMETA; ++s) Cp += (s < np) ? lsv[s] : 0.f;
    float logit[NMETA], c = 0.f, m = -1e30f;
#pragma unroll
    for (int s = 0; s < NMETA; ++s) { c += lsv[s]; logit[s] = (s < np) ? dot[s] * SCALE + (Cp - c) : -1e30f; m = fmaxf(m, logit[s]); }
    float l = 0.f, o0 = 0.f, o1 = 0.f;
#pragma unroll
    for (int s = 0; s < NMETA; ++s) { const float pe = (s < np) ? __expf(logit[s] - m) : 0.f; l += pe; o0 += pe * bflo(vw[s]); o1 += pe * bfhi(vw[s]); }
    const float il = 1.0f / l;
    *(unsigned*)(YG + qoff) = pk2(o0 * il * bflo(gw_), o1 * il * bfhi(gw_));
}

__global__ void __launch_bounds__(NTHREADS, 2) yoco_fwd(Args a) {
    extern __shared__ __attribute__((aligned(16))) unsigned char lds_raw[];
    LAS unsigned char* lds = (LAS unsigned char*)lds_raw;
    volatile LAS unsigned* MISC = (volatile LAS unsigned*)(lds + MISC_OFF);
    const int wv64_ = __builtin_amdgcn_readfirstlane(threadIdx.x >> 6) << 6;
    const int tid = opaque_tid();
    unsigned char* ws = a.ws;
    gu32* ctl = (gu32*)(ws + WS_CTL);
    for (int u = tid; u < (LDS_BYTES - LDSCTL_OFF) / 4; u += NTHREADS) ((LAS unsigned*)(lds + LDSCTL_OFF))[u] = 0u;
    __syncthreads();
    XcdBarrier bar; bar.bar = (unsigned*)ctl + CW_BAR; bar.x = 0; bar.st = MISC + 8;
    const bool multi = (a.ph_hi - a.ph_lo) > 1;
    if (multi) bar = xcd_barrier_post((unsigned*)ctl + CW_BAR, MISC + 8, tid == 0);
#define IN(k) (a.ph_lo <= (k) && (k) < a.ph_hi)
#define SEAM(k) do { if (IN(k) && IN((k) + 1)) xcd_barrier(bar, opaque_tid() == 0); } while (0)
    const bool psync = PANEL_SYNC && GEMM_FAST && gridDim.x == 256 && multi;
    unsigned* ctlw = (unsigned*)(ws + WS_CTL);
    const int pm_c = 8 * ((int)blockIdx.x & 7) + (((int)blockIdx.x >> 3) & 7);
#define PSEAM(k) do { if (!psync) SEAM(k); } while (0)
#define PANEL_ARRIVE(seam) do { if (psync && opaque_tid() == 0) __hip_atomic_fetch_add(ctlw + CW_PANEL + ((seam) * 64 + pm_c) * 16, 1u, __ATOMIC_RELAXED, __HIP_MEMORY_SCOPE_AGENT); } while (0)
#define PANEL_WAIT(seam) do { if (psync) wait_counter(ctlw + CW_PANEL + ((seam) * 64 + pm_c) * 16, 4u, ctlw + CW_TMO, opaque_tid() == 0); } while (0)
#define META_ARRIVE(seam) do { if (psync) { asm volatile("s_waitcnt vmcnt(0)" ::: "memory"); __syncthreads(); if (opaque_tid() == 0) __hip_atomic_fetch_add(ctlw + CW_METAF + (seam) * 64, 1u, __ATOMIC_RELAXED, __HIP_MEMORY_SCOPE_AGENT); } } while (0)
#define META_WAIT(seam) do { if (psync) wait_counter(ctlw + CW_METAF + (seam) * 64, 8u, ctlw + CW_TMO, opaque_tid() == 0); } while (0)

    float* SS = (float*)(ws + WS_CTL + CTL_SS); float* SSM = (float*)(ws + WS_CTL + CTL_SSM);
    bf16_t* XB = (bf16_t*)(ws + WS_XB); bf16_t* U = (bf16_t*)(ws + WS_U); bf16_t* G = (bf16_t*)(ws + WS_G); bf16_t* YG = (bf16_t*)(ws + WS_YG);
    bf16_t* KB = (bf16_t*)(ws + WS_K); bf16_t* VB = (bf16_t*)(ws + WS_V); float* XFM = (float*)(ws + WS_XFM);

    if (IN(0)) { for (int rep = 0; rep < NREP(0); ++rep) prep_phase(lds, a, wv64_); }
    SEAM(0);
    if (PROBE_PHASE == 100) { for (int rep = 0; rep < PROBE_REP; ++rep) xcd_barrier(bar, opaque_tid() == 0); }
    const int mb8 = (int)gridDim.x >= 64 ? (int)gridDim.x - 8 : 0;
#pragma unroll 1
    for (int l = 0; l < 2; ++l) {
        const int pb = 1 + 3 * l;
        unsigned char* wb = ws + WS_WA + (size_t)l * WA_STRIDE;
        if (IN(pb)) for (int rep = 0; rep < NREP(pb); ++rep) {
            EpiInA E{SS + l * MROWS, SSM + l * 16, U, G};
            if (l == 1 && opaque_bid() < 16) META_WAIT(0);
            if (opaque_bid() < 16) meta_gemm_job(lds, XB + (size_t)MPOS * DM, (const bf16_t*)wb, opaque_bid(), E, wv64_);
            if (l == 1) PANEL_WAIT(0);
#if GEMM_FAST
            { pg8::Gemm g{XB, (const bf16_t*)wb, MROWS, 2048, DM}; pg8::StaticOrder S; S.init(MROWS, 2048, (int)gridDim.x, (int)blockIdx.x);
              pg8::FastInA E2{SS + l * MROWS, ws};
              pg8::gemm_phase<pg8::FastInA, pg8::StaticOrder, true, true>(lds, g, S, E2, wv64_); }
#else
            naive_gemm_phase(lds, XB, (const bf16_t*)wb, 2048, E, wv64_);
#endif
        }
        SEAM(pb);
#if SCAN_FAST
        if (IN(pb + 1)) { for (int rep = 0; rep < NREP(pb + 1); ++rep) scan_phase_fast(lds, a, l, wv64_);
            if (PROBE_PHASE >= 200 && l == 0) { for (int rep = 0; rep < PROBE_REP; ++rep) scan_phase_fast<(PROBE_PHASE >= 200 ? PROBE_PHASE - 200 : 0)>(lds, a, l, wv64_); } }
#else
        if (IN(pb + 1)) { scan_phase_simple(lds, a, l, wv64_); }
#endif
        SEAM(pb + 1);
        if (IN(pb + 2)) for (int rep = 0; rep < NREP(pb + 2); ++rep) {
            const int lastrep = (rep + 1 < NREP(pb + 2)) ? 1 : 0;
            EpiOut E{a.in[I_X], a.out, XFM, XB, SS + (l + 1) * MROWS, SSM + (l + 1) * 16, l == 0 ? 0 : 1};
            if (opaque_bid() >= mb8 && opaque_bid() < mb8 + 8 && !lastrep) { meta_gemm_job(lds, YG + (size_t)MPOS * DM, (const bf16_t*)(wb + WA_WOUT), opaque_bid() - mb8, E, wv64_); META_ARRIVE(l); }
#if GEMM_FAST
            { pg8::Gemm g{YG, (const bf16_t*)(wb + WA_WOUT), MROWS, 1024, DM}; pg8::StaticOrder S; S.init(MROWS, 1024, (int)gridDim.x, (int)blockIdx.x);
              pg8::FastOut E2{a.in[I_X], a.out, XB, SS + (l + 1) * MROWS, l == 0 ? 0 : 1};
              pg8::gemm_phase<pg8::FastOut, pg8::StaticOrder, false, true>(lds, g, S, E2, wv64_);
              PANEL_ARRIVE(l); }
#else
            naive_gemm_phase(lds, YG, (const bf16_t*)(wb + WA_WOUT), 1024, E, wv64_);
#endif
        }
        PSEAM(pb + 2);
    }
    if (IN(7)) for (int rep = 0; rep < NREP(7); ++rep) {
        EpiQKV E{SS + 2 * MROWS, SSM + 2 * 16, a.in[I_KNORM], a.in[I_QNORM], ws, 0};
        if (opaque_bid() < 32) META_WAIT(1);
        if (opaque_bid() < 32) meta_gemm_job(lds, XB + (size_t)MPOS * DM, (const bf16_t*)(ws + WS_WKVQ), opaque_bid(), E, wv64_);
        PANEL_WAIT(1);
        f_phase(a, wv64_);
#if GEMM_FAST
        { pg8::Gemm g{XB, (const bf16_t*)(ws + WS_WKVQ), MROWS, 4096, DM}; pg8::StaticOrder S; S.init(MROWS, 4096, (int)gridDim.x, (int)blockIdx.x);
          pg8::FastQKV E2{SS + 2 * MROWS, a.in[I_KNORM], a.in[I_QNORM], ws, (LAS float*)(lds + EPI_OFF), 0};
          pg8::gemm_phase<pg8::FastQKV, pg8::StaticOrder, true, true>(lds, g, S, E2, wv64_);
          if (PROBE_PHASE == 300) { for (int r2 = 0; r2 < PROBE_REP; ++r2) { pg8::NullEpi E3; pg8::gemm_phase<pg8::NullEpi, pg8::StaticOrder, true, true>(lds, g, S, E3, wv64_); } } }
#else
        naive_gemm_phase(lds, XB, (const bf16_t*)(ws + WS_WKVQ), 4096, E, wv64_);
#endif
    }
    SEAM(7);
#if ATTN_FAST
    if (IN(8)) for (int rep = 0; rep < NREP(8); ++rep) { attn_meta_rows(a, wv64_); attn_phase_fast((char*)lds_raw, a, a.in[I_QNORM], 2 * rep, wv64_); }
#else
    if (IN(8)) { attn_phase_naive(a, wv64_); }
#endif
    SEAM(8);
    if (IN(9)) {
        EpiOut E{a.in[I_X], a.out, XFM, XB, SS + 3 * MROWS, SSM + 3 * 16, 1};
        if (opaque_bid() >= mb8 && opaque_bid() < mb8 + 8) { meta_gemm_job(lds, YG + (size_t)MPOS * DM, (const bf16_t*)(ws + WS_WOUTB), opaque_bid() - mb8, E, wv64_); META_ARRIVE(2); }
#if GEMM_FAST
        { pg8::Gemm g{YG, (const bf16_t*)(ws + WS_WOUTB), MROWS, 1024, DM}; pg8::StaticOrder S; S.init(MROWS, 1024, (int)gridDim.x, (int)blockIdx.x);
          pg8::FastOut E2{a.in[I_X], a.out, XB, SS + 3 * MROWS, 1};
          pg8::gemm_phase<pg8::FastOut, pg8::StaticOrder, false, true>(lds, g, S, E2, wv64_);
          PANEL_ARRIVE(2); }
#else
        naive_gemm_phase(lds, YG, (const bf16_t*)(ws + WS_WOUTB), 1024, E, wv64_);
#endif
    }
    PSEAM(9);
    if (IN(10)) for (int rep = 0; rep < NREP(10); ++rep) {
        EpiQKV E{SS + 3 * MROWS, SSM + 3 * 16, a.in[I_KNORM], a.in[I_QNORM] + HD, ws, 2};
        if (opaque_bid() < 16) META_WAIT(2);
        if (opaque_bid() < 16) meta_gemm_job(lds, XB + (size_t)MPOS * DM, (const bf16_t*)(ws + WS_WINB1), opaque_bid(), E, wv64_);
        PANEL_WAIT(2);
#if GEMM_FAST
        { pg8::Gemm g{XB, (const bf16_t*)(ws + WS_WINB1), MROWS, 2048, DM}; pg8::StaticOrder S; S.init(MROWS, 2048, (int)gridDim.x, (int)blockIdx.x);
          pg8::FastQKV E2{SS + 3 * MROWS, a.in[I_KNORM], a.in[I_QNORM] + HD, ws, (LAS float*)(lds + EPI_OFF), 2};
          pg8::gemm_phase<pg8::FastQKV, pg8::StaticOrder, true, true>(lds, g, S, E2, wv64_); }
#else
        naive_gemm_phase(lds, XB, (const bf16_t*)(ws + WS_WINB1), 2048, E, wv64_);
#endif
    }
    SEAM(10);
#if ATTN_FAST
    if (IN(11)) { attn_meta_rows(a, wv64_); attn_phase_fast((char*)lds_raw, a, a.in[I_QNORM] + HD, 1, wv64_); }
#else
    if (IN(11)) { attn_phase_naive(a, wv64_); }
#endif
    SEAM(11);
    if (IN(12)) {
        EpiOut E{a.in[I_X], a.out, XFM, XB, SS, SSM, 2};
#if GEMM_FAST
        { pg8::Gemm g{YG, (const bf16_t*)(ws + WS_WOUTB) + (size_t)DM * DM, MROWS, 1024, DM}; pg8::StaticOrder S; S.init(MROWS, 1024, (int)gridDim.x, (int)blockIdx.x);
          pg8::FastOut E2{a.in[I_X], a.out, XB, SS, 2};
          pg8::gemm_phase<pg8::FastOut, pg8::StaticOrder, false, true>(lds, g, S, E2, wv64_); }
#else
        naive_gemm_phase(lds, YG, (const bf16_t*)(ws + WS_WOUTB) + (size_t)DM * DM, 1024, E, wv64_);
#endif
    }
#undef IN
#undef SEAM
}

extern "C" void kernel_launch(void* const* d_in, const int* in_sizes, int n_in, void* d_out, int out_size, void* d_ws, size_t ws_size, hipStream_t stream) {
    static int grid = 0;
    if (grid == 0) {
        if (n_in != 20 || out_size != MROWS * DM || ws_size < WS_END) { fprintf(stderr, "kernel_launch: unexpected shapes (n_in %d out %d ws %zu)\n", n_in, out_size, ws_size); grid = -1; return; }
        int dev = 0, cus = 0, per_cu = 0;
        if (hipGetDevice(&dev) != hipSuccess || hipDeviceGetAttribute(&cus, hipDeviceAttributeMultiprocessorCount, dev) != hipSuccess) { grid = -1; return; }
        if (hipFuncSetAttribute((const void*)yoco_fwd, hipFuncAttributeMaxDynamicSharedMemorySize, LDS_BYTES) != hipSuccess) { fprintf(stderr, "kernel_launch: hipFuncSetAttribute failed\n"); grid = -1; return; }
        if (hipOccupancyMaxActiveBlocksPerMultiprocessor(&per_cu, (const void*)yoco_fwd, NTHREADS, LDS_BYTES) != hipSuccess || per_cu < 1) { fprintf(stderr, "kernel_launch: occupancy query says %d blocks per CU\n", per_cu); per_cu = 1; }
        (void)hipGetLastError();
        grid = cus < 256 ? cus : 256;
    }
    if (grid < 0) return;
    (void)hipMemsetAsync((char*)d_ws + WS_CTL, 0, CTL_ZERO_BYTES, stream);
    Args a{};
    for (int i = 0; i < 20; ++i) a.in[i] = (const float*)d_in[i];
    a.out = (float*)d_out; a.ws = (unsigned char*)d_ws;
#if MK_PER_PHASE
    for (int p = 0; p < NPHASES; ++p) { a.ph_lo = p; a.ph_hi = p + 1; hipLaunchKernelGGL(yoco_fwd, dim3(grid), dim3(NTHREADS), LDS_BYTES, stream, a); }
#else
    a.ph_lo = 0; a.ph_hi = NPHASES;
    hipLaunchKernelGGL(yoco_fwd, dim3(grid), dim3(NTHREADS), LDS_BYTES, stream, a);
#endif
}
```

Baseline: 942.1 us.

## Split meta-token GEMMs finer, prefetch residual into LDS, static attention unit bins

```diff
diff --git a/kernel.hip b/kernel.hip
--- a/kernel.hip
+++ b/kernel.hip
@@ -43,6 +43,7 @@
 
 constexpr size_t MiB = 1u << 20;
 constexpr size_t WS_CTL = 0, CTL_ZERO_BYTES = 1 * MiB;
+constexpr int CW_HQC = 1024, CW_HQS = 2048;
 constexpr int CW_PANEL = 10240, CW_METAF = 13312;
 constexpr int CW_TMO = 0, CW_CODE = 1, CW_BAR = 4096, CW_Q = 8192;
 constexpr size_t CTL_SS = 65536;
@@ -166,6 +167,7 @@
     __syncthreads();
 }
 struct EpiInA {
+    static constexpr int NARROW8 = 0;
     const float* ss; const float* ssm; bf16_t* U; bf16_t* G;
     template <bool META> __device__ __forceinline__ void run(int row, int grp, int l32, f32x4 v) const {
         const float s = META ? ssm[row] : ss[row];
@@ -181,6 +183,7 @@
     }
 };
 struct EpiOut {
+    static constexpr int NARROW8 = 1;
     const float* base; float* out; float* xfm; bf16_t* XB; float* ssn; float* ssmn; int mode;
     template <bool META> __device__ __forceinline__ void run(int row, int grp, int l32, f32x4 v) const {
         const int col = grp * 128 + 4 * l32;
@@ -201,9 +204,71 @@
             if (l32 == 0) atomicAdd(META ? (ssmn + row) : (ssn + row), q);
         }
     }
+    __device__ __forceinline__ void run_meta8(int row, int cb0, int c4, f32x4 v) const {
+        const int col = cb0 + 4 * c4;
+        const size_t pr = (size_t)(MPOS + row);
+        const f32x4 x = *(const f32x4*)(xfm + (size_t)row * DM + col) + v;
+        *(f32x4*)(xfm + (size_t)row * DM + col) = x;
+        if (mode != 2) {
+            u32x2 w; w.x = pk2(x[0], x[1]); w.y = pk2(x[2], x[3]);
+            __hip_atomic_store((unsigned long long*)(XB + pr * DM + col), ((unsigned long long)w.y << 32) | w.x, __ATOMIC_RELAXED, __HIP_MEMORY_SCOPE_AGENT);
+            float q = (x[0] * x[0] + x[1] * x[1]) + (x[2] * x[2] + x[3] * x[3]);
+            q += __shfl_xor(q, 1); q += __shfl_xor(q, 2); q += __shfl_xor(q, 4);
+            if (c4 == 0) atomicAdd(ssmn + row, q);
+        }
+    }
 };
 struct EpiQKV {
+    static constexpr int NARROW8 = 2;
     const float* ss; const float* ssm; const float* knorm; const float* qnorm; unsigned char* ws; int kind_off;
+    __device__ __forceinline__ void run_qkv32(LAS unsigned char* lds, int jb, int row, int c4, f32x4 v, int tid, int sm) const {
+        const int grp = jb >> 2, kind = kind_off + (grp >> 3), head = grp & 7;
+        const size_t boff = kind == 0 ? WS_K : (kind == 1 ? WS_V : (kind == 2 ? WS_U : WS_G));
+        bf16_t* dst = (bf16_t*)(ws + boff);
+        float* MQ = (float*)(ws + WS_END);
+        unsigned* ctlw_ = (unsigned*)(ws + WS_CTL);
+        float* hqs = (float*)(ctlw_ + CW_HQS) + (sm * 32 + grp) * 16;
+        if (tid < 128) {
+            v = v * __builtin_amdgcn_rsqf(ssm[row] * (1.0f / DM) + EPS);
+            if (kind == 1 || kind == 3) {
+                if (kind == 3) {
+#pragma unroll
+                    for (int i = 0; i < 4; ++i) v[i] = v[i] * sigmoidf_(v[i]); }
+                const int col = head * HD + (jb & 3) * 32 + 4 * c4;
+                u32x2 w; w.x = pk2(v[0], v[1]); w.y = pk2(v[2], v[3]);
+#pragma unroll
+                for (int b = 0; b < NB; ++b) *(u32x2*)(dst + ((size_t)(b * TP + MPOS + row)) * DM + col) = w;
+            } else {
+                const __amdgpu_buffer_rsrc_t mr = __builtin_amdgcn_make_buffer_rsrc(MQ, (short)0, 16 * 4096 * 4, 0x00020000);
+                __builtin_amdgcn_raw_buffer_store_b128((u32x4){__float_as_uint(v[0]), __float_as_uint(v[1]), __float_as_uint(v[2]), __float_as_uint(v[3])}, mr, (unsigned)((row * 4096 + jb * 32 + 4 * c4) * 4), 0, 16);
+                float q = (v[0] * v[0] + v[1] * v[1]) + (v[2] * v[2] + v[3] * v[3]);
+                q += __shfl_xor(q, 1); q += __shfl_xor(q, 2); q += __shfl_xor(q, 4);
+                if (c4 == 0) atomicAdd(hqs + row, q);
+            }
+        }
+        if (kind == 0 || kind == 2) {
+            asm volatile("s_waitcnt vmcnt(0)" ::: "memory");
+            __syncthreads();
+            LAS unsigned* slot = (LAS unsigned*)lds;
+            if (tid == 0) { const unsigned old = __hip_atomic_fetch_add(ctlw_ + CW_HQC + sm * 32 + grp, 1u, __ATOMIC_RELAXED, __HIP_MEMORY_SCOPE_AGENT);
+                            if (old == 3u) __builtin_amdgcn_fence(__ATOMIC_ACQUIRE, "agent");
+                            asm volatile("s_waitcnt vmcnt(0)" ::: "memory"); *slot = old; }
+            __syncthreads();
+            const unsigned old = *slot;
+            __syncthreads();
+            if (old == 3u) {
+                const int r2 = tid >> 5, l32 = tid & 31;
+                const f32x4 x = *(const f32x4*)(MQ + r2 * 4096 + grp * 128 + 4 * l32);
+                const float sq = __hip_atomic_load(hqs + r2, __ATOMIC_RELAXED, __HIP_MEMORY_SCOPE_AGENT);
+                const f32x4 gw = *(const f32x4*)((kind == 0 ? knorm : qnorm) + 4 * l32);
+                const f32x4 y = x * __builtin_amdgcn_rsqf(sq * (1.0f / HD) + EPS) * gw;
+                const int col = head * HD + 4 * l32;
+                u32x2 w; w.x = pk2(y[0], y[1]); w.y = pk2(y[2], y[3]);
+#pragma unroll
+                for (int b = 0; b < NB; ++b) *(u32x2*)(dst + ((size_t)(b * TP + MPOS + r2)) * DM + col) = w;
+            }
+        }
+    }
     template <bool META> __device__ __forceinline__ void run(int row, int grp, int l32, f32x4 v) const {
         const float s = META ? ssm[row] : ss[row];
         const float rs = 1.0f / sqrtf(s * (1.0f / DM) + EPS);
@@ -309,6 +374,11 @@
 #define PG8_SB(b, h) ((4 + (b) * 2 + (h)) * HTB)
 #define PG8_STAGE(bufoff, gbase, voff) do { _Pragma("unroll") for (int _i = 0; _i < 2; ++_i) \
         __builtin_amdgcn_global_load_lds((const unsigned*)((const char*)(gbase) + (voff)[_i]), (LAS unsigned*)(lds + (bufoff) + ldsw + _i * 8192), 16, 0, 0); } while (0)
+#define PG8_STAGE2(bufoff, gbase, v0_, v1_) do { \
+        __builtin_amdgcn_global_load_lds((const unsigned*)((const char*)(gbase) + (v0_)), (LAS unsigned*)(lds + (bufoff) + ldsw), 16, 0, 0); \
+        __builtin_amdgcn_global_load_lds((const unsigned*)((const char*)(gbase) + (v1_)), (LAS unsigned*)(lds + (bufoff) + ldsw + 8192), 16, 0, 0); } while (0)
+#define PG8_RC(p) ((unsigned)(((p) >> 3) * 262144 + (((p) >> 1) & 3) * 32768 + ((p) & 1) * 256))
+#define PG8_RSTAGE(bufoff, p0, gnorm, vnorm) do { if (rl) PG8_STAGE2(bufoff, rbase, rvoff + PG8_RC(p0), rvoff + PG8_RC((p0) + 1)); else PG8_STAGE(bufoff, gnorm, vnorm); } while (0)
 #define PG8_LDA(dst, b, h) do { _Pragma("unroll") for (int m = 0; m < 4; ++m) _Pragma("unroll") for (int k = 0; k < 2; ++k) dst[m][k] = *(const LAS bf16x8*)(lds + PG8_SA(b, h) + aoff + m * 2048 + k * 1024); } while (0)
 #define PG8_LDB(dst, b, h) do { _Pragma("unroll") for (int n = 0; n < 2; ++n) _Pragma("unroll") for (int k = 0; k < 2; ++k) dst[n][k] = *(const LAS bf16x8*)(lds + PG8_SB(b, h) + boff + n * 2048 + k * 1024); } while (0)
 #define PG8_MMA(ai, bj, At, Bt) do { __builtin_amdgcn_s_setprio(1); _Pragma("unroll") for (int m = 0; m < 4; ++m) _Pragma("unroll") for (int n = 0; n < 2; ++n) _Pragma("unroll") for (int k = 0; k < 2; ++k) \
@@ -344,8 +414,11 @@
         PG8_STAGE(PG8_SB(1, 0), cB + kstep, voffB); PG8_STAGE(PG8_SA(1, 0), cA + kstep, voffA); PG8_STAGE(PG8_SB(1, 1), cB + hstep + kstep, voffB);
         PG8_WAIT_V(6); PG8_BAR;
     }
+    bool rok = false; bool rdone = false;
+    if constexpr (Epi::RESID) { rok = E.resid_ok(); }
     for (;;) {
         const bool has_next = S.next(ui + 1, nxt);
+        if constexpr (Epi::RESID) { rdone = rok && !has_next && SP2; }
         const char* nA = has_next ? (const char*)g.A + a_tile_bytes(nxt.pm, K) : cA; const char* nB = has_next ? (const char*)g.Bt + (size_t)nxt.pn * tstep : cB;
         for (int t = 0; t < nt; t += 2) {
             const bool last = (t == nt - 2);
@@ -354,13 +427,17 @@
             const char* a3 = a2 + kstep; const char* b3 = b2 + kstep;
             if (last && has_next) S.a_ready(nxt);
             if constexpr (SP2) {
+            const bool rl = Epi::RESID && last && !has_next && rok;
+            const char* rbase = nullptr; unsigned rvoff = 0u;
+            if constexpr (Epi::RESID) { if (rl) { rbase = (const char*)E.resid_base();
+                const int lane_ = opaque_tid() & 63; rvoff = (unsigned)(((size_t)(prow(cur.pm * BM) + wr * 64 + (lane_ & 15)) * DM + (size_t)cur.pn * BM + wc * 32 + 8 * (lane_ >> 4)) * 2); } }
             PG8_LDB(B0, 0, 0); PG8_LDB(B1, 0, 1); PG8_SCHED; PG8_LDA(At, 0, 0); PG8_STAGE(PG8_SA(1, 1), a1 + hstep, voffA);
             PG8_WAIT_V(8); PG8_WAIT_L(0); PG8_BAR; PG8_MMA(0, 0, At, B0); PG8_MMA(0, 1, At, B1); PG8_BAR; PG8_SCHED;
-            PG8_LDA(At, 0, 1); PG8_STAGE(PG8_SB(0, 0), b2, voffB); PG8_STAGE(PG8_SB(0, 1), b2 + hstep, voffB); PG8_STAGE(PG8_SA(0, 0), a2, voffA);
+            PG8_LDA(At, 0, 1); PG8_RSTAGE(PG8_SB(0, 0), 0, b2, voffB); PG8_RSTAGE(PG8_SB(0, 1), 2, b2 + hstep, voffB); PG8_RSTAGE(PG8_SA(0, 0), 4, a2, voffA);
             PG8_WAIT_V(8); PG8_WAIT_L(0); PG8_BAR; PG8_MMA(1, 0, At, B0); PG8_MMA(1, 1, At, B1); PG8_BAR; PG8_SCHED;
-            PG8_LDB(B0, 1, 0); PG8_LDB(B1, 1, 1); PG8_SCHED; PG8_LDA(At, 1, 0); PG8_STAGE(PG8_SA(0, 1), a2 + hstep, voffA);
+            PG8_LDB(B0, 1, 0); PG8_LDB(B1, 1, 1); PG8_SCHED; PG8_LDA(At, 1, 0); PG8_RSTAGE(PG8_SA(0, 1), 6, a2 + hstep, voffA);
             PG8_WAIT_V(8); PG8_WAIT_L(0); PG8_BAR; PG8_MMA(0, 0, At, B0); PG8_MMA(0, 1, At, B1); PG8_BAR; PG8_SCHED;
-            PG8_LDA(At, 1, 1); PG8_STAGE(PG8_SB(1, 0), b3, voffB); PG8_STAGE(PG8_SB(1, 1), b3 + hstep, voffB); PG8_STAGE(PG8_SA(1, 0), a3, voffA);
+            PG8_LDA(At, 1, 1); PG8_RSTAGE(PG8_SB(1, 0), 8, b3, voffB); PG8_RSTAGE(PG8_SB(1, 1), 10, b3 + hstep, voffB); PG8_RSTAGE(PG8_SA(1, 0), 12, a3, voffA);
             PG8_WAIT_V(8); PG8_WAIT_L(0); PG8_BAR; PG8_MMA(1, 0, At, B0); PG8_MMA(1, 1, At, B1); PG8_BAR; PG8_SCHED;
             } else {
             PG8_LDB(B0, 0, 0); PG8_SCHED; PG8_LDA(At, 0, 0); PG8_STAGE(PG8_SA(1, 1), a1 + hstep, voffA);
@@ -382,7 +459,7 @@
             }
         }
         if constexpr (ALIGN_EPI) { if (wr == 0) PG8_BAR; }
-        E(acc, cur, wr, wc, fr, fq); S.done(cur);
+        E(acc, cur, wr, wc, fr, fq, lds, rdone); S.done(cur);
         if (!has_next) break;
 #pragma unroll
         for (int a = 0; a < 2; ++a)
@@ -401,6 +478,8 @@
 #undef PG8_SA
 #undef PG8_SB
 #undef PG8_STAGE
+#undef PG8_STAGE2
+#undef PG8_RSTAGE
 #undef PG8_LDA
 #undef PG8_LDB
 #undef PG8_MMA
@@ -411,9 +490,9 @@
 }
 
 struct FastInA {
-    static constexpr bool PERM = true;
+    static constexpr bool PERM = true, RESID = false;
     const float* ss; unsigned char* ws;
-    __device__ __forceinline__ void operator()(const f32x4 (&acc)[2][2][4][2], const Unit& u, int wr, int wc, int fr, int fq) const {
+    __device__ __forceinline__ void operator()(const f32x4 (&acc)[2][2][4][2], const Unit& u, int wr, int wc, int fr, int fq, LAS unsigned char*, bool) const {
         const int r0 = u.pm * BM + wr * 64 + fr;
         const size_t pr0 = (size_t)prow(u.pm * BM) + wr * 64 + fr;
         bf16_t* dst = (bf16_t*)(ws + (u.pn < 4 ? WS_U : WS_G));
@@ -438,8 +517,11 @@
     }
 };
 struct FastOut {
-    static constexpr bool PERM = true;
+    static constexpr bool PERM = true, RESID = true;
     const float* base; float* out; bf16_t* XB; float* ssn; int mode;
+    __device__ __forceinline__ const bf16_t* resid_base() const { return XB; }
+    __device__ __forceinline__ bool resid_ok() const { return mode != 0; }
+    static __device__ __forceinline__ constexpr int rslot(int sidx) { return (sidx == 0 ? 4 : sidx == 1 ? 5 : sidx == 2 ? 0 : sidx == 3 ? 1 : sidx == 4 ? 6 : sidx == 5 ? 7 : 2) * HTB; }
     template <int MODE> __device__ __forceinline__ float piece(const f32x4 b0, const f32x4 b1, const f32x4 a0, const f32x4 a1, size_t off, size_t xb_byte, const __amdgpu_buffer_rsrc_t xbr) const {
         const f32x4 x0 = b0 + a0, x1 = b1 + a1;
         if constexpr (MODE == 2) { *(f32x4*)(out + off) = x0; *(f32x4*)(out + off + 4) = x1; return 0.f; }
@@ -449,20 +531,29 @@
             return (x0[0] * x0[0] + x0[1] * x0[1]) + (x0[2] * x0[2] + x0[3] * x0[3]) + (x1[0] * x1[0] + x1[1] * x1[1]) + (x1[2] * x1[2] + x1[3] * x1[3]);
         }
     }
-    template <int MODE> __device__ __forceinline__ void run(const f32x4 (&acc)[2][2][4][2], const Unit& u, int wr, int wc, int fr, int fq) const {
+    template <int MODE> __device__ __forceinline__ void run(const f32x4 (&acc)[2][2][4][2], const Unit& u, int wr, int wc, int fr, int fq, LAS unsigned char* lds, bool pre) const {
         const int r0 = u.pm * BM + wr * 64 + fr;
         const size_t pr0 = (size_t)prow(u.pm * BM) + wr * 64 + fr;
         const int col0 = u.pn * BM + wc * 32 + 8 * fq;
         const __amdgpu_buffer_rsrc_t xbr = act_rsrc(XB);
         if constexpr (MODE != 0) {
             u32x4 res[2][4][2];
+            if (pre) {
+                asm volatile("s_waitcnt vmcnt(0)" ::: "memory");
+                res[1][3][0] = *(const u32x4*)(XB + (pr0 + HALF + 48) * DM + col0); res[1][3][1] = *(const u32x4*)(XB + (pr0 + HALF + 48) * DM + col0 + HALF);
+                const LAS unsigned char* lp = lds + (wr * 4 + wc) * 1024 + (fq * 16 + fr) * 16;
+#pragma unroll
+                for (int p = 0; p < 14; ++p) res[p >> 3][(p >> 1) & 3][p & 1] = *(const LAS u32x4*)(lp + rslot(p >> 1) + (p & 1) * 8192);
+            } else {
 #pragma unroll
             for (int ai = 0; ai < 2; ++ai)
 #pragma unroll
                 for (int m = 0; m < 4; ++m)
 #pragma unroll
                     for (int bj = 0; bj < 2; ++bj) res[ai][m][bj] = *(const u32x4*)(XB + (pr0 + ai * HALF + m * 16) * DM + col0 + bj * HALF);
+            }
             asm volatile("" ::: "memory");
+            float qs[2][4];
 #pragma unroll
             for (int ai = 0; ai < 2; ++ai)
 #pragma unroll
@@ -473,8 +564,18 @@
                     for (int bj = 0; bj < 2; ++bj) { const u32x4 w = res[ai][m][bj];
                         q += piece<MODE>((f32x4){bflo(w.x), bfhi(w.x), bflo(w.y), bfhi(w.y)}, (f32x4){bflo(w.z), bfhi(w.z), bflo(w.w), bfhi(w.w)}, acc[ai][bj][m][0], acc[ai][bj][m][1],
                                          (size_t)r * DM + col0 + bj * HALF, ((pr0 + ai * HALF + m * 16) * DM + col0 + bj * HALF) * 2, xbr); }
-                    if constexpr (MODE != 2) { q += __shfl_xor(q, 16); q += __shfl_xor(q, 32); if (fq == 0) atomicAdd(ssn + r, q); }
+                    qs[ai][m] = q;
                 }
+            if constexpr (MODE != 2) {
+#pragma unroll
+                for (int ai = 0; ai < 2; ++ai) {
+                    const auto r01 = __builtin_amdgcn_permlane16_swap(__float_as_uint(qs[ai][0]), __float_as_uint(qs[ai][1]), false, false);
+                    const auto r23 = __builtin_amdgcn_permlane16_swap(__float_as_uint(qs[ai][2]), __float_as_uint(qs[ai][3]), false, false);
+                    const float s01 = __uint_as_float(r01[0]) + __uint_as_float(r01[1]), s23 = __uint_as_float(r23[0]) + __uint_as_float(r23[1]);
+                    const auto rt = __builtin_amdgcn_permlane32_swap(__float_as_uint(s01), __float_as_uint(s23), false, false);
+                    atomicAdd(ssn + r0 + ai * HALF + fq * 16, __uint_as_float(rt[0]) + __uint_as_float(rt[1]));
+                }
+            }
         } else {
             f32x4 rbuf[2][2][2][2];
 #define FO_LOAD(slot, ai, mp) do { _Pragma("unroll") for (int mm_ = 0; mm_ < 2; ++mm_) _Pragma("unroll") for (int bj_ = 0; bj_ < 2; ++bj_) { \
@@ -495,13 +596,13 @@
 #undef FO_CB
         }
     }
-    __device__ __forceinline__ void operator()(const f32x4 (&acc)[2][2][4][2], const Unit& u, int wr, int wc, int fr, int fq) const {
-        if (mode == 0) run<0>(acc, u, wr, wc, fr, fq); else if (mode == 1) run<1>(acc, u, wr, wc, fr, fq); else run<2>(acc, u, wr, wc, fr, fq);
+    __device__ __forceinline__ void operator()(const f32x4 (&acc)[2][2][4][2], const Unit& u, int wr, int wc, int fr, int fq, LAS unsigned char* lds, bool pre) const {
+        if (mode == 0) run<0>(acc, u, wr, wc, fr, fq, lds, false); else if (mode == 1) run<1>(acc, u, wr, wc, fr, fq, lds, pre); else run<2>(acc, u, wr, wc, fr, fq, lds, pre);
     }
 };
 struct NullEpi {
-    static constexpr bool PERM = true;
-    __device__ __forceinline__ void operator()(const f32x4 (&acc)[2][2][4][2], const Unit&, int, int, int, int) const {
+    static constexpr bool PERM = true, RESID = false;
+    __device__ __forceinline__ void operator()(const f32x4 (&acc)[2][2][4][2], const Unit&, int, int, int, int, LAS unsigned char*, bool) const {
 #pragma unroll
         for (int ai = 0; ai < 2; ++ai)
 #pragma unroll
@@ -511,9 +612,9 @@
     }
 };
 struct FastQKV {
-    static constexpr bool PERM = true;
+    static constexpr bool PERM = true, RESID = false;
     const float* ss; const float* knorm; const float* qnorm; unsigned char* ws; LAS float* P; int kind_off;
-    __device__ __forceinline__ void operator()(const f32x4 (&acc)[2][2][4][2], const Unit& u, int wr, int wc, int fr, int fq) const {
+    __device__ __forceinline__ void operator()(const f32x4 (&acc)[2][2][4][2], const Unit& u, int wr, int wc, int fr, int fq, LAS unsigned char*, bool) const {
         const int kind = kind_off + (u.pn >> 2);
         const int r0 = u.pm * BM + wr * 64 + fr;
         const size_t pr0 = (size_t)prow(u.pm * BM) + wr * 64 + fr;
@@ -531,19 +632,39 @@
             const float* gp = (kind == 0 ? knorm : qnorm) + wc * 32 + 8 * fq;
             g0 = *(const f32x4*)gp; g1 = *(const f32x4*)(gp + 4);
 #pragma unroll
+            for (int ai = 0; ai < 2; ++ai) {
+                const float svq = fq == 0 ? ssv[ai][0] : (fq == 1 ? ssv[ai][1] : (fq == 2 ? ssv[ai][2] : ssv[ai][3]));
+                const float rs2 = __builtin_amdgcn_rcpf(svq * (1.0f / DM) + EPS);
+#pragma unroll
+                for (int bj = 0; bj < 2; ++bj) {
+                    float qs[4];
+#pragma unroll
+                    for (int m = 0; m < 4; ++m) { const f32x4 a0 = acc[ai][bj][m][0], a1 = acc[ai][bj][m][1];
+                        qs[m] = (a0[0] * a0[0] + a0[1] * a0[1]) + (a0[2] * a0[2] + a0[3] * a0[3]) + (a1[0] * a1[0] + a1[1] * a1[1]) + (a1[2] * a1[2] + a1[3] * a1[3]); }
+                    const auto r01 = __builtin_amdgcn_permlane16_swap(__float_as_uint(qs[0]), __float_as_uint(qs[1]), false, false);
+                    const auto r23 = __builtin_amdgcn_permlane16_swap(__float_as_uint(qs[2]), __float_as_uint(qs[3]), false, false);
+                    const float s01 = __uint_as_float(r01[0]) + __uint_as_float(r01[1]), s23 = __uint_as_float(r23[0]) + __uint_as_float(r23[1]);
+                    const auto rt = __builtin_amdgcn_permlane32_swap(__float_as_uint(s01), __float_as_uint(s23), false, false);
+                    P[((ai * HALF + wr * 64 + fq * 16 + fr) * 2 + bj) * 4 + wc] = (__uint_as_float(rt[0]) + __uint_as_float(rt[1])) * rs2;
+                }
+            }
+            asm volatile("s_waitcnt lgkmcnt(0)" ::: "memory"); __builtin_amdgcn_s_barrier(); asm volatile("" ::: "memory");
+        }
+        asm volatile("" ::: "memory");
+        if (nrm) tail<1>(acc, ssv, g0, g1, dst, pr0, col0, wr, fr);
+        else if (kind == 3) tail<2>(acc, ssv, g0, g1, dst, pr0, col0, wr, fr);
+        else tail<0>(acc, ssv, g0, g1, dst, pr0, col0, wr, fr);
+    }
+    template <int KD> __device__ __forceinline__ void tail(const f32x4 (&acc)[2][2][4][2], const float (&ssv)[2][4], const f32x4 g0, const f32x4 g1, bf16_t* dst, size_t pr0, int col0, int wr, int fr) const {
+        f32x4 p4[2][4][2];
+        if constexpr (KD == 1) {
+#pragma unroll
             for (int ai = 0; ai < 2; ++ai)
 #pragma unroll
-                for (int m = 0; m < 4; ++m) {
-                    const float rs2 = __builtin_amdgcn_rcpf(ssv[ai][m] * (1.0f / DM) + EPS);
-#pragma unroll
-                    for (int bj = 0; bj < 2; ++bj) { const f32x4 a0 = acc[ai][bj][m][0], a1 = acc[ai][bj][m][1];
-                        float q = (a0[0] * a0[0] + a0[1] * a0[1]) + (a0[2] * a0[2] + a0[3] * a0[3]) + (a1[0] * a1[0] + a1[1] * a1[1]) + (a1[2] * a1[2] + a1[3] * a1[3]);
-                        q += __shfl_xor(q, 16); q += __shfl_xor(q, 32);
-                        if (fq == 0) P[((ai * HALF + wr * 64 + m * 16 + fr) * 2 + bj) * 4 + wc] = q * rs2; }
-                }
-            asm volatile("s_waitcnt lgkmcnt(0)" ::: "memory"); __builtin_amdgcn_s_barrier(); asm volatile("" ::: "memory");
-        }
-        asm volatile("" ::: "memory");
+                for (int m = 0; m < 4; ++m)
+#pragma unroll
+                    for (int bj = 0; bj < 2; ++bj) p4[ai][m][bj] = *(const LAS f32x4*)(P + ((ai * HALF + wr * 64 + m * 16 + fr) * 2 + bj) * 4);
+        }
 #pragma unroll
         for (int ai = 0; ai < 2; ++ai)
 #pragma unroll
@@ -553,10 +674,10 @@
 #pragma unroll
                 for (int bj = 0; bj < 2; ++bj) {
                     float sc = rs;
-                    if (nrm) { const f32x4 p4 = *(const LAS f32x4*)(P + ((ai * HALF + wr * 64 + m * 16 + fr) * 2 + bj) * 4);
-                        sc = rs * __builtin_amdgcn_rsqf(((p4[0] + p4[1]) + (p4[2] + p4[3])) * (1.0f / HD) + EPS); }
-                    f32x4 v0 = acc[ai][bj][m][0] * sc * g0, v1 = acc[ai][bj][m][1] * sc * g1;
-                    if (kind == 3) {
+                    if constexpr (KD == 1) { const f32x4 q4 = p4[ai][m][bj]; sc = rs * __builtin_amdgcn_rsqf(((q4[0] + q4[1]) + (q4[2] + q4[3])) * (1.0f / HD) + EPS); }
+                    f32x4 v0 = acc[ai][bj][m][0] * sc, v1 = acc[ai][bj][m][1] * sc;
+                    if constexpr (KD == 1) { v0 = v0 * g0; v1 = v1 * g1; }
+                    if constexpr (KD == 2) {
 #pragma unroll
                         for (int i = 0; i < 4; ++i) { v0[i] = v0[i] * sigmoidf_(v0[i]); v1[i] = v1[i] * sigmoidf_(v1[i]); } }
                     u32x4 w; w.x = cvt_pk_bf16(v0[0], v0[1]); w.y = cvt_pk_bf16(v0[2], v0[3]); w.z = cvt_pk_bf16(v1[0], v1[1]); w.w = cvt_pk_bf16(v1[2], v1[3]);
@@ -604,6 +725,43 @@
     for (int ww = 0; ww < 8; ++ww) v += *(const LAS f32x4*)(P + (ww * 16 + row) * 128 + 4 * l32);
     __syncthreads();
     E.template run<true>(row, grp, l32, v);
+}
+
+template <class Epi>
+__device__ __forceinline__ void meta_gemm_job32(LAS unsigned char* lds, const bf16_t* A16, const bf16_t* Bt, int jb, const Epi& E, int wv64_, int sm = 0) {
+    const int tid = opaque_tid(), lane = tid & 63, w = __builtin_amdgcn_readfirstlane(tid >> 6);
+    const int fr = lane & 15, fq = lane >> 4;
+    f32x4 acc[2] = {(f32x4){0.f, 0.f, 0.f, 0.f}, (f32x4){0.f, 0.f, 0.f, 0.f}};
+    {
+        bf16x8 af[4], bfr[4][2];
+#pragma unroll
+        for (int ks = 0; ks < 4; ++ks) {
+            const int k = 128 * w + 32 * ks + 8 * fq;
+            af[ks] = *(const bf16x8*)(A16 + (size_t)fr * DM + k);
+#pragma unroll
+            for (int f = 0; f < 2; ++f) bfr[ks][f] = *(const bf16x8*)(Bt + (size_t)(jb * 32 + 16 * f + fr) * DM + k);
+        }
+#pragma unroll
+        for (int ks = 0; ks < 4; ++ks) { asm volatile("" : "+v"(af[ks]), "+v"(bfr[ks][0]), "+v"(bfr[ks][1]) :: "memory"); }
+#pragma unroll
+        for (int ks = 0; ks < 4; ++ks)
+#pragma unroll
+            for (int f = 0; f < 2; ++f) acc[f] = __builtin_amdgcn_mfma_f32_16x16x32_bf16(af[ks], bfr[ks][f], acc[f], 0, 0, 0);
+    }
+    LAS float* P = (LAS float*)lds;
+    __syncthreads();
+#pragma unroll
+    for (int f = 0; f < 2; ++f)
+#pragma unroll
+        for (int r = 0; r < 4; ++r) P[(w * 16 + 4 * fq + r) * 32 + 16 * f + fr] = acc[f][r];
+    __syncthreads();
+    const int row = (tid >> 3) & 15, c4 = tid & 7;
+    f32x4 v = (f32x4){0.f, 0.f, 0.f, 0.f};
+#pragma unroll
+    for (int ww = 0; ww < 8; ++ww) v += *(const LAS f32x4*)(P + (ww * 16 + row) * 32 + 4 * c4);
+    __syncthreads();
+    if constexpr (Epi::NARROW8 == 2) E.run_qkv32(lds, jb, row, c4, v, tid, sm);
+    else if (tid < 128) { if constexpr (Epi::NARROW8 == 1) E.run_meta8(row, jb * 32, c4, v); else E.template run<true>(row, (jb * 32) >> 7, ((jb * 32) & 127) / 4 + c4, v); }
 }
 
 __device__ __forceinline__ void prep_transpose_item(const float* W, int ldw, int col0, const float* g, int K, bf16_t* WT, int row_off, LAS float* scr, int kb, int nb, int lane) {
@@ -892,9 +1050,16 @@
             const float P2 = P1 * av[2], hl2 = av[2] * hl1 + bv[2];
             const float P3 = P2 * av[3], hl3 = av[3] * hl2 + bv[3];
             float A = P3, Bc = hl3;
-            { const float At = __shfl_up(A, 16), Bt = __shfl_up(Bc, 16); if (fq >= 1) { Bc = A * Bt + Bc; A = A * At; } }
-            { const float At = __shfl_up(A, 32), Bt = __shfl_up(Bc, 32); if (fq >= 2) { Bc = A * Bt + Bc; A = A * At; } }
-            float Ae = __shfl_up(A, 16), Be = __shfl_up(Bc, 16); if (fq == 0) { Ae = 1.f; Be = 0.f; }
+            const auto sa_ = __builtin_amdgcn_permlane16_swap(__float_as_uint(A), __float_as_uint(A), false, false);
+            const auto sb_ = __builtin_amdgcn_permlane16_swap(__float_as_uint(Bc), __float_as_uint(Bc), false, false);
+            const float a0_ = __uint_as_float(sa_[0]), a1_ = __uint_as_float(sa_[1]), b0_ = __uint_as_float(sb_[0]), b1_ = __uint_as_float(sb_[1]);
+            const float pa_ = a1_ * a0_, pb_ = a1_ * b0_ + b1_;
+            const auto ta_ = __builtin_amdgcn_permlane32_swap(__float_as_uint(pa_), __float_as_uint(pa_), false, false);
+            const auto tb_ = __builtin_amdgcn_permlane32_swap(__float_as_uint(pb_), __float_as_uint(pb_), false, false);
+            const float pa0_ = __uint_as_float(ta_[0]), pa1_ = __uint_as_float(ta_[1]), pb0_ = __uint_as_float(tb_[0]), pb1_ = __uint_as_float(tb_[1]);
+            A = pa1_ * pa0_; Bc = pa1_ * pb0_ + pb1_;
+            const float ba_ = (fq & 1) ? a0_ : 1.f, bb_ = (fq & 1) ? b0_ : 0.f;
+            const float Ae = fq >= 2 ? ba_ * pa0_ : ba_, Be = fq >= 2 ? ba_ * pb0_ + bb_ : bb_;
             LAS f32x2* cp = (LAS f32x2*)(lds + L_CP + buf * 1024);
             { LAS f32x2* cw_ = fq == 3 ? cp + (rb * 2 + cb) * 16 + fr : (LAS f32x2*)(lds + L_DUMP + 2048) + lane; *cw_ = (f32x2){A, Bc}; }
             if (!(ABL & 16)) __syncthreads();
@@ -1099,10 +1264,7 @@
     SLOAD_H(cur.K(), cur.V(), cur.jlo * KVBLK); VMW(); SWRITE_HK(0);
     __syncthreads();
 }
-__device__ __forceinline__ int make_bias(char* lds, const float* ls, int sel, int P0, int wv64_);
-__device__ __forceinline__ int next_ticket(char* lds, unsigned* counter, int wv64_);
-__device__ __forceinline__ void block(const BlockRef& cur, BlockRef& nxt, bool& more, unsigned* counter, const float* LSg, const unsigned char* order, int sel,
-                                      int skv, char* lds, const LAS float* biasL, float Bqk, Seam& S, int wv64_) {
+__device__ __forceinline__ void block(const BlockRef& cur, const BlockRef& nxt, int skv, char* lds, const LAS float* biasL, float Bqk, Seam& S, int wv64_) {
     const int tid = opaque_tid(), wid = __builtin_amdgcn_readfirstlane(tid >> 6), lane = tid & 63, r32 = lane & 31, hi = lane >> 5;
     const int P0c = cur.P0();
     int j_hi = (P0c + QB - 1) / KVBLK + 1; if (j_hi > skv / KVBLK) j_hi = skv / KVBLK;
@@ -1143,12 +1305,6 @@
     }
     const bool even = (NT & 1) == 0;
     if (even) { ROT(); SBAR(); qkt(rc, pB0, pB1, K_lds, bh_ + KBASE(NT - 1), r32, hi, S.qr); SBAR(); }
-    {
-        int t1 = next_ticket(lds, counter, wv64_);
-        more = t1 < 64;
-        if (more) { t1 = (int)order[t1 & 63]; const int jl_ = make_bias(lds, LSg + (size_t)(t1 & 7) * TP, sel ^ 1, RPOS + (7 - (t1 >> 3)) * 256, wv64_); nxt.ws = cur.ws; nxt.g = cur.g; nxt.t = t1; nxt.jlo = jl_; }
-        else nxt = cur;
-    }
     SLOAD_H(nxt.K(), nxt.V(), nxt.jlo * KVBLK); SBAR();
     { const bf16* nq_ = nxt.Q() + (size_t)(wid * QBLK + r32) * RS + hi * 8;
 #pragma unroll
@@ -1174,8 +1330,10 @@
 #pragma unroll
       for (int r = 0; r < 16; ++r) { const int orow = crow(r, hi);
 #pragma unroll
-        for (int d0 = 0; d0 < 4; ++d0) { const float v = o[d0][r] * rli[r]; const float vn = __shfl_xor(v, 1);
-            if ((r32 & 1) == 0) *(LAS unsigned*)(stg + orow * 256 + (d0 * 32 + r32) * 2) = cvtpk(v, vn); } }
+        for (int d0 = 0; d0 < 4; ++d0) { const float v = o[d0][r] * rli[r];
+            const float vn = __uint_as_float((unsigned)__builtin_amdgcn_update_dpp(0, (int)__float_as_uint(v), 0xB1, 0xF, 0xF, false));
+            const bool odd_ = (r32 & 1) != 0;
+            *(LAS unsigned*)(stg + orow * 256 + (d0 * 32 + (r32 & ~1)) * 2) = cvtpk(odd_ ? vn : v, odd_ ? v : vn); } }
       asm volatile("s_waitcnt lgkmcnt(0)" ::: "memory");
 #pragma unroll
       for (int i = 0; i < 8; ++i) { const int row = 4 * i + (lane >> 4), ch = lane & 15;
@@ -1257,21 +1415,31 @@
     unsigned* counter = (unsigned*)(ws + WS_CTL) + CW_Q + (qsel * 8 + g) * 64;
     (void)vcu;
 #define ATT_REF(R, t_, jlo_) do { R.ws = ws; R.g = g; R.t = (t_); R.jlo = (jlo_); } while (0)
-    static constexpr unsigned char UNIT_ORDER[64] = {5, 6, 7, 4, 12, 13, 14, 15, 20, 21, 22, 23, 28, 29, 30, 31, 3, 11, 19, 27, 35, 36, 37, 38, 39, 2, 10, 18, 26, 34, 42, 43, 44, 45, 46, 47, 1, 9, 17, 25, 33, 41, 0, 8, 16, 24, 32, 40, 48, 49, 50, 51, 52, 53, 54, 55, 56, 57, 58, 59, 60, 61, 62, 63};
+    static constexpr unsigned char UNIT_ORDER[64] = {4, 5, 6, 7, 3, 11, 12, 13, 14, 15, 19, 20, 21, 22, 23, 27, 28, 29, 30, 31, 2, 10, 18, 26, 34, 35, 36, 37, 38, 39, 42, 43,
+                                                     44, 45, 46, 47, 1, 9, 17, 25, 33, 41, 0, 8, 16, 24, 32, 40, 48, 49, 50, 51, 52, 53, 54, 55, 56, 57, 58, 59, 60, 61, 62, 63};
 #define ATT_UNIT(tk) ((int)UNIT_ORDER[(tk) & 63])
     static constexpr unsigned char UNIT_BIN[96] = {9, 0, 50, 45, 49, 54, 42, 48, 51, 44, 47, 60, 46, 43, 62, 36, 53, 58, 37, 34, 255, 39, 18, 255, 35, 26, 255, 19, 1, 255, 3, 25, 255, 38, 2, 255, 27, 41, 255, 11, 33, 255,
         17, 55, 52, 10, 32, 61, 6, 255, 255, 7, 255, 255, 5, 255, 255, 31, 8, 255, 30, 24, 255, 29, 16, 255, 28, 40, 255, 22, 56, 255, 20, 57, 255, 21, 63, 255, 23, 59, 255, 14, 255, 255, 4, 255, 255, 13, 255, 255, 12, 255, 255, 15, 255, 255};
+    const bool paired = (((G_ - g + 7) >> 3) == 32);
     int t0 = att::next_ticket(lds, counter, wv64_);
+    const int tk0 = t0;
+    int nfetch = 0;
     if (t0 < 64) {
         int sel = 0;
         att::BlockRef cur, nxt;
-        t0 = ATT_UNIT(t0);
+        t0 = (paired && tk0 < 32) ? (int)UNIT_BIN[3 * tk0] : ATT_UNIT(t0);
         { const int jl = att::make_bias(lds, LS + (size_t)(g * NH + (t0 & 7)) * TP, sel, RPOS + (7 - (t0 >> 3)) * 256, wv64_); ATT_REF(cur, t0, jl); }
         att::Seam S;
         att::prime(cur, lds, S, wv64_);
         for (;;) {
-            bool more = false;
-            att::block(cur, nxt, more, counter, LS + (size_t)(g * NH) * TP, UNIT_ORDER, sel, TP, lds, biasL + sel * TP, Bqk, S, wv64_);
+            ++nfetch;
+            int t1;
+            if (paired) t1 = (nfetch < 3 && tk0 < 32) ? (int)UNIT_BIN[3 * tk0 + nfetch] : 255;
+            else { t1 = att::next_ticket(lds, counter, wv64_); t1 = t1 < 64 ? ATT_UNIT(t1) : 255; }
+            const bool more = t1 < 64;
+            if (more) { const int jl = att::make_bias(lds, LS + (size_t)(g * NH + (t1 & 7)) * TP, sel ^ 1, RPOS + (7 - (t1 >> 3)) * 256, wv64_); ATT_REF(nxt, t1, jl); }
+            else nxt = cur;
+            att::block(cur, nxt, TP, lds, biasL + sel * TP, Bqk, S, wv64_);
             if (!more) break;
             cur = nxt; sel ^= 1;
         }
@@ -1337,7 +1505,7 @@
 #define PANEL_ARRIVE(seam) do { if (psync && opaque_tid() == 0) __hip_atomic_fetch_add(ctlw + CW_PANEL + ((seam) * 64 + pm_c) * 16, 1u, __ATOMIC_RELAXED, __HIP_MEMORY_SCOPE_AGENT); } while (0)
 #define PANEL_WAIT(seam) do { if (psync) wait_counter(ctlw + CW_PANEL + ((seam) * 64 + pm_c) * 16, 4u, ctlw + CW_TMO, opaque_tid() == 0); } while (0)
 #define META_ARRIVE(seam) do { if (psync) { asm volatile("s_waitcnt vmcnt(0)" ::: "memory"); __syncthreads(); if (opaque_tid() == 0) __hip_atomic_fetch_add(ctlw + CW_METAF + (seam) * 64, 1u, __ATOMIC_RELAXED, __HIP_MEMORY_SCOPE_AGENT); } } while (0)
-#define META_WAIT(seam) do { if (psync) wait_counter(ctlw + CW_METAF + (seam) * 64, 8u, ctlw + CW_TMO, opaque_tid() == 0); } while (0)
+#define META_WAIT(seam) do { if (psync) wait_counter(ctlw + CW_METAF + (seam) * 64, 32u, ctlw + CW_TMO, opaque_tid() == 0); } while (0)
 
     float* SS = (float*)(ws + WS_CTL + CTL_SS); float* SSM = (float*)(ws + WS_CTL + CTL_SSM);
     bf16_t* XB = (bf16_t*)(ws + WS_XB); bf16_t* U = (bf16_t*)(ws + WS_U); bf16_t* G = (bf16_t*)(ws + WS_G); bf16_t* YG = (bf16_t*)(ws + WS_YG);
@@ -1346,15 +1514,15 @@
     if (IN(0)) { for (int rep = 0; rep < NREP(0); ++rep) prep_phase(lds, a, wv64_); }
     SEAM(0);
     if (PROBE_PHASE == 100) { for (int rep = 0; rep < PROBE_REP; ++rep) xcd_barrier(bar, opaque_tid() == 0); }
-    const int mb8 = (int)gridDim.x >= 64 ? (int)gridDim.x - 8 : 0;
+    const int mb8 = (int)gridDim.x >= 128 ? (int)gridDim.x - 32 : 0;
 #pragma unroll 1
     for (int l = 0; l < 2; ++l) {
         const int pb = 1 + 3 * l;
         unsigned char* wb = ws + WS_WA + (size_t)l * WA_STRIDE;
         if (IN(pb)) for (int rep = 0; rep < NREP(pb); ++rep) {
             EpiInA E{SS + l * MROWS, SSM + l * 16, U, G};
-            if (l == 1 && opaque_bid() < 16) META_WAIT(0);
-            if (opaque_bid() < 16) meta_gemm_job(lds, XB + (size_t)MPOS * DM, (const bf16_t*)wb, opaque_bid(), E, wv64_);
+            if (l == 1 && opaque_bid() < 64) META_WAIT(0);
+            for (int jb = opaque_bid(); jb < 64; jb += (int)gridDim.x) meta_gemm_job32(lds, XB + (size_t)MPOS * DM, (const bf16_t*)wb, jb, E, wv64_);
             if (l == 1) PANEL_WAIT(0);
 #if GEMM_FAST
             { pg8::Gemm g{XB, (const bf16_t*)wb, MROWS, 2048, DM}; pg8::StaticOrder S; S.init(MROWS, 2048, (int)gridDim.x, (int)blockIdx.x);
@@ -1375,10 +1543,10 @@
         if (IN(pb + 2)) for (int rep = 0; rep < NREP(pb + 2); ++rep) {
             const int lastrep = (rep + 1 < NREP(pb + 2)) ? 1 : 0;
             EpiOut E{a.in[I_X], a.out, XFM, XB, SS + (l + 1) * MROWS, SSM + (l + 1) * 16, l == 0 ? 0 : 1};
-            if (opaque_bid() >= mb8 && opaque_bid() < mb8 + 8 && !lastrep) { meta_gemm_job(lds, YG + (size_t)MPOS * DM, (const bf16_t*)(wb + WA_WOUT), opaque_bid() - mb8, E, wv64_); META_ARRIVE(l); }
+            if (opaque_bid() >= mb8 && !lastrep) { bool any_ = false; for (int jb = opaque_bid() - mb8; jb < 32; jb += (int)gridDim.x) { meta_gemm_job32(lds, YG + (size_t)MPOS * DM, (const bf16_t*)(wb + WA_WOUT), jb, E, wv64_); any_ = true; } if (any_) META_ARRIVE(l); }
 #if GEMM_FAST
             { pg8::Gemm g{YG, (const bf16_t*)(wb + WA_WOUT), MROWS, 1024, DM}; pg8::StaticOrder S; S.init(MROWS, 1024, (int)gridDim.x, (int)blockIdx.x);
-              pg8::FastOut E2{a.in[I_X], a.out, XB, SS + (l + 1) * MROWS, l == 0 ? 0 : 1};
+              pg8::FastOut E2{a.in[I_X], a.out, XB, SS + (l + 1) * MROWS, 1};
               pg8::gemm_phase<pg8::FastOut, pg8::StaticOrder, false, true>(lds, g, S, E2, wv64_);
               PANEL_ARRIVE(l); }
 #else
@@ -1389,8 +1557,8 @@
     }
     if (IN(7)) for (int rep = 0; rep < NREP(7); ++rep) {
         EpiQKV E{SS + 2 * MROWS, SSM + 2 * 16, a.in[I_KNORM], a.in[I_QNORM], ws, 0};
-        if (opaque_bid() < 32) META_WAIT(1);
-        if (opaque_bid() < 32) meta_gemm_job(lds, XB + (size_t)MPOS * DM, (const bf16_t*)(ws + WS_WKVQ), opaque_bid(), E, wv64_);
+        if (opaque_bid() < 128) META_WAIT(1);
+        for (int jb = opaque_bid(); jb < 128; jb += (int)gridDim.x) meta_gemm_job32(lds, XB + (size_t)MPOS * DM, (const bf16_t*)(ws + WS_WKVQ), jb, E, wv64_, 0);
         PANEL_WAIT(1);
         f_phase(a, wv64_);
 #if GEMM_FAST
@@ -1411,7 +1579,7 @@
     SEAM(8);
     if (IN(9)) {
         EpiOut E{a.in[I_X], a.out, XFM, XB, SS + 3 * MROWS, SSM + 3 * 16, 1};
-        if (opaque_bid() >= mb8 && opaque_bid() < mb8 + 8) { meta_gemm_job(lds, YG + (size_t)MPOS * DM, (const bf16_t*)(ws + WS_WOUTB), opaque_bid() - mb8, E, wv64_); META_ARRIVE(2); }
+        if (opaque_bid() >= mb8) { bool any_ = false; for (int jb = opaque_bid() - mb8; jb < 32; jb += (int)gridDim.x) { meta_gemm_job32(lds, YG + (size_t)MPOS * DM, (const bf16_t*)(ws + WS_WOUTB), jb, E, wv64_); any_ = true; } if (any_) META_ARRIVE(2); }
 #if GEMM_FAST
         { pg8::Gemm g{YG, (const bf16_t*)(ws + WS_WOUTB), MROWS, 1024, DM}; pg8::StaticOrder S; S.init(MROWS, 1024, (int)gridDim.x, (int)blockIdx.x);
           pg8::FastOut E2{a.in[I_X], a.out, XB, SS + 3 * MROWS, 1};
@@ -1424,8 +1592,8 @@
     PSEAM(9);
     if (IN(10)) for (int rep = 0; rep < NREP(10); ++rep) {
         EpiQKV E{SS + 3 * MROWS, SSM + 3 * 16, a.in[I_KNORM], a.in[I_QNORM] + HD, ws, 2};
-        if (opaque_bid() < 16) META_WAIT(2);
-        if (opaque_bid() < 16) meta_gemm_job(lds, XB + (size_t)MPOS * DM, (const bf16_t*)(ws + WS_WINB1), opaque_bid(), E, wv64_);
+        if (opaque_bid() < 64) META_WAIT(2);
+        for (int jb = opaque_bid(); jb < 64; jb += (int)gridDim.x) meta_gemm_job32(lds, XB + (size_t)MPOS * DM, (const bf16_t*)(ws + WS_WINB1), jb, E, wv64_, 1);
         PANEL_WAIT(2);
 #if GEMM_FAST
         { pg8::Gemm g{XB, (const bf16_t*)(ws + WS_WINB1), MROWS, 2048, DM}; pg8::StaticOrder S; S.init(MROWS, 2048, (int)gridDim.x, (int)blockIdx.x);
@@ -1459,7 +1627,7 @@
 extern "C" void kernel_launch(void* const* d_in, const int* in_sizes, int n_in, void* d_out, int out_size, void* d_ws, size_t ws_size, hipStream_t stream) {
     static int grid = 0;
     if (grid == 0) {
-        if (n_in != 20 || out_size != MROWS * DM || ws_size < WS_END) { fprintf(stderr, "kernel_launch: unexpected shapes (n_in %d out %d ws %zu)\n", n_in, out_size, ws_size); grid = -1; return; }
+        if (n_in != 20 || out_size != MROWS * DM || ws_size < WS_END + 16 * 4096 * 4) { fprintf(stderr, "kernel_launch: unexpected shapes (n_in %d out %d ws %zu)\n", n_in, out_size, ws_size); grid = -1; return; }
         int dev = 0, cus = 0, per_cu = 0;
         if (hipGetDevice(&dev) != hipSuccess || hipDeviceGetAttribute(&cus, hipDeviceAttributeMultiprocessorCount, dev) != hipSuccess) { grid = -1; return; }
         if (hipFuncSetAttribute((const void*)yoco_fwd, hipFuncAttributeMaxDynamicSharedMemorySize, LDS_BYTES) != hipSuccess) { fprintf(stderr, "kernel_launch: hipFuncSetAttribute failed\n"); grid = -1; return; }
```

Measured after the change: 882.4 us. 6.3% less time.
